# Kernel optimization log

Hardware: AMD Instinct MI355X
Metric: run time of the kernel (lower is better)

The kernel has to match this reference:

```python
"""One inference step of a hybrid decoder layer (Hymba-style parallel head groups):
macaron half-step SwiGLU FFN -> parallel [RWKV-7 time mixing | RetNet retention] head groups
-> macaron half-step SwiGLU FFN, every sub-layer wrapped in sandwich RMSNorm.

Inputs:
  x_prompt  (BATCH, SEQ, D_MODEL)          new sequences, positions 0..SEQ-1
  x_sample  (DEC_BATCH, DEC_SEQ, D_MODEL)  new tokens at positions PAST_LEN..PAST_LEN+DEC_SEQ-1
  state_shift (DEPTH, DEC_BATCH, D_MODEL)               last normalised mixer-input row (token shift)
  state_wkv   (DEPTH, DEC_BATCH, H_A, HEAD_A, HEAD_A)   RWKV-7 matrix state [value, key]
  state_ret   (DEPTH, DEC_BATCH, H_R, HEAD_R, HEAD_R)   retention state [key, value]
  weights (leading DEPTH axis).
Output tuple:
  (y_prompt (BATCH,SEQ,D_MODEL), y_sample (DEC_BATCH,DEC_SEQ,D_MODEL),
   shift_prompt (DEPTH,BATCH,D_MODEL), wkv_prompt (DEPTH,BATCH,H_A,HEAD_A,HEAD_A),
   ret_prompt (DEPTH,BATCH,H_R,HEAD_R,HEAD_R),
   shift_sample (DEPTH,DEC_BATCH,D_MODEL), wkv_sample (DEPTH,DEC_BATCH,H_A,HEAD_A,HEAD_A),
   ret_sample (DEPTH,DEC_BATCH,H_R,HEAD_R,HEAD_R))
"""
import jax, jax.numpy as jnp
from jax import lax


D_MODEL = 1024
BATCH = 8
SEQ = 2048
DEPTH = 1
DEC_BATCH = 128
DEC_SEQ = 4
PAST_LEN = 16384

D_MIX = D_MODEL
D_A = D_MIX // 2
HEAD_A = 64
H_A = D_A // HEAD_A
D_R = D_MIX - D_A
H_R = 4
HEAD_R = D_R // H_R
LORA_W = 64
LORA_A = 64
LORA_G = 128
D_FF = 2816
RET_CHUNK = 128
ROPE_BASE = 10000.0
EPS = 1e-6
GN_EPS_A = 64e-5
GN_EPS_R = 1e-5
N_SHIFT = 3 * D_A + LORA_W + LORA_A + LORA_G
N_COLS = N_SHIFT + 4 * D_R


def rms_norm(x, g):
    xf = x.astype(jnp.float32)
    y = xf * lax.rsqrt(jnp.mean(xf * xf, axis=-1, keepdims=True) + EPS)
    return (y * g.astype(jnp.float32)).astype(x.dtype)


def swiglu(h, wg, wu, wd):
    return (jax.nn.silu(h @ wg) * (h @ wu)) @ wd


def head_norm(y, eps):
    mu = jnp.mean(y, axis=-1, keepdims=True)
    var = jnp.mean(jnp.square(y - mu), axis=-1, keepdims=True)
    yn = (y - mu) * lax.rsqrt(var + eps)
    return yn.reshape(y.shape[0], y.shape[1], -1)


def rope(x, pos):
    half = x.shape[-1] // 2
    inv = ROPE_BASE ** (-jnp.arange(half, dtype=jnp.float32) / half)
    ang = pos.astype(jnp.float32)[:, None] * inv[None, :]
    cos = jnp.cos(ang)[None, :, None, :]
    sin = jnp.sin(ang)[None, :, None, :]
    x1, x2 = x[..., :half], x[..., half:]
    return jnp.concatenate([x1 * cos - x2 * sin, x1 * sin + x2 * cos], axis=-1)


def rwkv7_group(mixed, s0, w0, w2, a0, a2, g2, k_k, k_a, r_k, lnx_w, lnx_b):
    B, T, _ = mixed.shape
    f = mixed.astype(jnp.float32)
    o1, o2, o3 = D_A, 2 * D_A, 3 * D_A
    o4, o5 = o3 + LORA_W, o3 + LORA_W + LORA_A
    r, k, v = f[..., :o1], f[..., o1:o2], f[..., o2:o3]
    wd, ad, gd = f[..., o3:o4], f[..., o4:o5], f[..., o5:]
    w = -jax.nn.softplus(-(w0 + jnp.tanh(wd) @ w2)) - 0.5
    decay = jnp.exp(-jnp.exp(w))
    a = jax.nn.sigmoid(a0 + ad @ a2)
    g = jax.nn.sigmoid(gd) @ g2
    hd = lambda t: t.reshape(B, T, H_A, HEAD_A)
    kk = hd(k * k_k)
    kk = kk / jnp.maximum(jnp.sqrt(jnp.sum(kk * kk, axis=-1, keepdims=True)), 1e-12)
    k = k * (1.0 + (a - 1.0) * k_a)
    rh, kh, vh = hd(r), hd(k), hd(v)
    a_vec = -kk
    b_vec = kk * hd(a)
    xs = tuple(t.transpose(1, 0, 2, 3) for t in (rh, hd(decay), kh, vh, a_vec, b_vec))

    def step(S, inp):
        r_t, w_t, k_t, v_t, a_t, b_t = inp
        sa = jnp.einsum('bhij,bhj->bhi', S, a_t)
        S = S * w_t[:, :, None, :] + sa[..., None] * b_t[:, :, None, :] + v_t[..., None] * k_t[:, :, None, :]
        y = jnp.einsum('bhij,bhj->bhi', S, r_t)
        return S, y

    S, ys = lax.scan(step, s0.astype(jnp.float32), xs)
    ys = ys.transpose(1, 0, 2, 3)
    y = head_norm(ys, GN_EPS_A) * lnx_w + lnx_b
    bonus = (jnp.sum(rh * kh * r_k, axis=-1, keepdims=True) * vh).reshape(B, T, D_A)
    y = (y + bonus) * g
    return y.astype(mixed.dtype), S


def retention_chunked(q, k, v, s0):
    B, T, H, D = q.shape
    C = min(RET_CHUNK, T)
    n = T // C
    lg = jnp.log1p(-jnp.exp2(-5.0 - jnp.arange(H, dtype=jnp.float32)))
    idx = jnp.arange(C, dtype=jnp.float32)
    diff = idx[:, None] - idx[None, :]
    dmask = jnp.where(diff >= 0, jnp.exp(lg[:, None, None] * jnp.maximum(diff, 0.0)), 0.0)
    q_dec = jnp.exp(lg[:, None] * (idx + 1.0))
    k_dec = jnp.exp(lg[:, None] * (C - 1.0 - idx))
    c_dec = jnp.exp(lg * C)

    def to_chunks(t):
        return t.reshape(B, n, C, H, D).transpose(1, 0, 3, 2, 4)

    def step(S, inp):
        qc, kc, vc = inp
        inner = jnp.einsum('bhid,bhjd->bhij', qc, kc) * dmask
        y = jnp.einsum('bhij,bhje->bhie', inner, vc) + jnp.einsum('bhid,bhde->bhie', qc * q_dec[..., None], S)
        S = S * c_dec[:, None, None] + jnp.einsum('bhjd,bhje->bhde', kc * k_dec[..., None], vc)
        return S, y

    S, ys = lax.scan(step, s0.astype(jnp.float32), (to_chunks(q), to_chunks(k), to_chunks(v)))
    y = ys.transpose(1, 0, 3, 2, 4).reshape(B, T, H, D)
    return y, S


def retention_group(pr, s0, pos, gn_w):
    B, T, _ = pr.shape
    f = pr.astype(jnp.float32)
    hd = lambda t: t.reshape(B, T, H_R, HEAD_R)
    q = rope(hd(f[..., :D_R]), pos)
    k = rope(hd(f[..., D_R:2 * D_R]), pos) * (HEAD_R ** -0.5)
    v = hd(f[..., 2 * D_R:3 * D_R])
    g = f[..., 3 * D_R:]
    y, S = retention_chunked(q, k, v, s0)
    y = head_norm(y, GN_EPS_R) * gn_w
    y = jax.nn.silu(g) * y
    return y.astype(pr.dtype), S


def hybrid_layer(x, prev_h, wkv0, ret0, pos, p):
    (norm_g, f1g, f1u, f1d, w_in, mu, w0, w2, a0, a2, g2, k_k, k_a, r_k,
     lnx_w, lnx_b, gn_w, w_out, f2g, f2u, f2d) = p
    x = x + 0.5 * rms_norm(swiglu(rms_norm(x, norm_g[0]), f1g, f1u, f1d), norm_g[1])
    h = rms_norm(x, norm_g[2])
    h_ext = jnp.concatenate([prev_h[:, None, :].astype(h.dtype), h], axis=1)
    ps = h_ext @ w_in[:, :N_SHIFT]
    cur, prv = ps[:, 1:], ps[:, :-1]
    mixed = cur + (prv - cur) * mu
    ya, wkv_new = rwkv7_group(mixed, wkv0, w0, w2, a0, a2, g2, k_k, k_a, r_k, lnx_w, lnx_b)
    pr = h @ w_in[:, N_SHIFT:]
    yr, ret_new = retention_group(pr, ret0, pos, gn_w)
    mix = jnp.concatenate([ya, yr], axis=-1) @ w_out
    x = x + rms_norm(mix, norm_g[3])
    x = x + 0.5 * rms_norm(swiglu(rms_norm(x, norm_g[4]), f2g, f2u, f2d), norm_g[5])
    return x, h[:, -1], wkv_new, ret_new


def setup_inputs(seed: int = 0) -> dict:
    key = jax.random.key(seed)
    ks = jax.random.split(key, 26)
    nrm = lambda k, shape, s: s * jax.random.normal(k, shape, jnp.float32)
    return {
        'x_prompt': nrm(ks[0], (BATCH, SEQ, D_MODEL), 1.0),
        'x_sample': nrm(ks[1], (DEC_BATCH, DEC_SEQ, D_MODEL), 1.0),
        'state_shift': nrm(ks[2], (DEPTH, DEC_BATCH, D_MODEL), 1.0),
        'state_wkv': nrm(ks[3], (DEPTH, DEC_BATCH, H_A, HEAD_A, HEAD_A), 0.3),
        'state_ret': nrm(ks[4], (DEPTH, DEC_BATCH, H_R, HEAD_R, HEAD_R), 1.0),
        'norm_g': 1.0 + nrm(ks[5], (DEPTH, 6, D_MODEL), 0.05),
        'ffn1_wg': nrm(ks[6], (DEPTH, D_MODEL, D_FF), D_MODEL ** -0.5),
        'ffn1_wu': nrm(ks[7], (DEPTH, D_MODEL, D_FF), D_MODEL ** -0.5),
        'ffn1_wd': nrm(ks[8], (DEPTH, D_FF, D_MODEL), D_FF ** -0.5),
        'w_in': nrm(ks[9], (DEPTH, D_MODEL, N_COLS), D_MODEL ** -0.5),
        'mu_shift': jax.random.uniform(ks[10], (DEPTH, N_SHIFT), jnp.float32),
        'w0': jnp.linspace(-5.0, 0.5, D_A, dtype=jnp.float32)[None, :] + nrm(ks[11], (DEPTH, D_A), 0.1),
        'w2': nrm(ks[12], (DEPTH, LORA_W, D_A), LORA_W ** -0.5),
        'a0': nrm(ks[13], (DEPTH, D_A), 0.1),
        'a2': nrm(ks[14], (DEPTH, LORA_A, D_A), LORA_A ** -0.5),
        'g2': nrm(ks[15], (DEPTH, LORA_G, D_A), LORA_G ** -0.5),
        'k_k': 0.85 + nrm(ks[16], (DEPTH, D_A), 0.05),
        'k_a': 1.0 + nrm(ks[17], (DEPTH, D_A), 0.05),
        'r_k': nrm(ks[18], (DEPTH, H_A, HEAD_A), 0.1),
        'lnx_w': 1.0 + nrm(ks[19], (DEPTH, D_A), 0.05),
        'lnx_b': nrm(ks[20], (DEPTH, D_A), 0.02),
        'ret_gn_w': 1.0 + nrm(ks[21], (DEPTH, D_R), 0.05),
        'w_out': nrm(ks[22], (DEPTH, D_MIX, D_MODEL), D_MIX ** -0.5),
        'ffn2_wg': nrm(ks[23], (DEPTH, D_MODEL, D_FF), D_MODEL ** -0.5),
        'ffn2_wu': nrm(ks[24], (DEPTH, D_MODEL, D_FF), D_MODEL ** -0.5),
        'ffn2_wd': nrm(ks[25], (DEPTH, D_FF, D_MODEL), D_FF ** -0.5),
    }


def reference(x_prompt, x_sample, state_shift, state_wkv, state_ret, norm_g, ffn1_wg, ffn1_wu, ffn1_wd,
              w_in, mu_shift, w0, w2, a0, a2, g2, k_k, k_a, r_k, lnx_w, lnx_b, ret_gn_w, w_out,
              ffn2_wg, ffn2_wu, ffn2_wd):
    Bp, Tp, _ = x_prompt.shape
    Ts = x_sample.shape[1]
    pos_p = jnp.arange(Tp, dtype=jnp.int32)
    pos_s = PAST_LEN + jnp.arange(Ts, dtype=jnp.int32)
    yp, ys = x_prompt, x_sample
    sh_p, wk_p, rt_p, sh_s, wk_s, rt_s = [], [], [], [], [], []
    for l in range(DEPTH):
        p = (norm_g[l], ffn1_wg[l], ffn1_wu[l], ffn1_wd[l], w_in[l], mu_shift[l], w0[l], w2[l], a0[l],
             a2[l], g2[l], k_k[l], k_a[l], r_k[l], lnx_w[l], lnx_b[l], ret_gn_w[l], w_out[l],
             ffn2_wg[l], ffn2_wu[l], ffn2_wd[l])
        zero_shift = jnp.zeros((Bp, D_MODEL), x_prompt.dtype)
        zero_wkv = jnp.zeros((Bp, H_A, HEAD_A, HEAD_A), jnp.float32)
        zero_ret = jnp.zeros((Bp, H_R, HEAD_R, HEAD_R), jnp.float32)
        yp, a1, b1, c1 = hybrid_layer(yp, zero_shift, zero_wkv, zero_ret, pos_p, p)
        ys, a2_, b2, c2 = hybrid_layer(ys, state_shift[l], state_wkv[l], state_ret[l], pos_s, p)
        sh_p.append(a1); wk_p.append(b1); rt_p.append(c1)
        sh_s.append(a2_); wk_s.append(b2); rt_s.append(c2)
    shift_prompt = jnp.stack(sh_p)
    wkv_prompt = jnp.stack(wk_p)
    ret_prompt = jnp.stack(rt_p)
    shift_sample = jnp.stack(sh_s)
    wkv_sample = jnp.stack(wk_s)
    ret_sample = jnp.stack(rt_s)
    return (yp, ys, shift_prompt, wkv_prompt, ret_prompt, shift_sample, wkv_sample, ret_sample)
```

## Files before the change

### kernel.hip

```cpp
#include <hip/hip_runtime.h>
#include <hip/hip_cooperative_groups.h>
#include <cstdio>
#include <cstdint>
namespace cg = cooperative_groups;

__device__ __forceinline__ int fresh_tid() { int t = threadIdx.x; asm volatile("" : "+v"(t)); return t; }
namespace pg8 {
#define PG8_LAS __attribute__((address_space(3)))
typedef unsigned short bf16_t;
typedef short bf16x8 __attribute__((ext_vector_type(8)));
typedef float f32x4 __attribute__((ext_vector_type(4)));
typedef unsigned u32x4 __attribute__((ext_vector_type(4)));
typedef unsigned u32x2 __attribute__((ext_vector_type(2)));
constexpr int BM = 256, BK = 64, HALF = 128, HTB = HALF * BK * 2, STAGE_BYTES = 8 * HTB, NXCD = 8, WGM = 8;

__host__ __device__ __forceinline__ int lds_byte(int r, int c) { const int st = (r >> 4) * 2 + (c >> 5), rr = r & 15, cc = c & 31, ob = rr * 64 + cc * 2; return st * 1024 + (ob ^ (((ob >> 9) & 1) << 5)); }
__host__ __device__ __forceinline__ void stage_rc(int b, int& R, int& C) { const int st = b / 1024, sb = b % 1024, swz = sb ^ (((sb >> 9) & 1) << 5); R = (st >> 1) * 16 + swz / 64; C = (st & 1) * 32 + (swz % 64) / 2; }
__host__ __device__ __forceinline__ int perm32(int rho) { const int n = rho >> 4, i = rho & 15; return 8 * (i >> 2) + 4 * n + (i & 3); }

struct Unit { int pm, pn; };
struct Gemm { const bf16_t* A; const bf16_t* Bt; int M, N, K; };

struct StaticOrder {
    int nM, nN, nwg, G, c;
    __host__ __device__ void init(int M, int N, int G_, int c_) { nM = M / BM; nN = N / BM; nwg = nM * nN; G = G_; c = c_; }
    __host__ __device__ bool next(int i, Unit& u) const {
        const long L = (long)i * G + c; if (L >= nwg) return false;
        int wgid = (int)L; { const int q = nwg / NXCD, r = nwg % NXCD, xcd = wgid % NXCD, off = wgid / NXCD; wgid = (xcd < r ? xcd * (q + 1) : r * (q + 1) + (xcd - r) * q) + off; }
        const int nig = WGM * nN, gid = wgid / nig, fm = gid * WGM, gsz = (nM - fm) < WGM ? (nM - fm) : WGM;
        u.pm = fm + ((wgid % nig) % gsz); u.pn = (wgid % nig) / gsz; return true;
    }
    __device__ __forceinline__ void a_ready(const Unit&) const {}
    __device__ __forceinline__ void done(const Unit&) const {}
};

__device__ __forceinline__ unsigned cvt_pk_bf16(float lo, float hi) { unsigned r; asm volatile("v_cvt_pk_bf16_f32 %0, %1, %2" : "=v"(r) : "v"(lo), "v"(hi)); return r; }

struct EpiF32 {
    static constexpr bool PERM = false;
    float* C; int ldc;
    __device__ __forceinline__ void operator()(const f32x4 (&acc)[2][2][4][2], const Unit& u, int wr, int wc, int fr, int fq) const {
        const int row0 = u.pm * BM + wr * 64 + fr, col0 = u.pn * BM + wc * 32 + 4 * fq;
#pragma unroll
        for (int ai = 0; ai < 2; ++ai)
#pragma unroll
            for (int m = 0; m < 4; ++m) { float* rowp = C + (size_t)(row0 + ai * HALF + m * 16) * ldc + col0;
#pragma unroll
                for (int bj = 0; bj < 2; ++bj)
#pragma unroll
                    for (int n = 0; n < 2; ++n) *(f32x4*)(rowp + bj * HALF + n * 16) = acc[ai][bj][m][n]; }
    }
};
struct EpiBf16 {
    static constexpr bool PERM = true;
    bf16_t* O; int ldc;
    __device__ __forceinline__ void operator()(const f32x4 (&acc)[2][2][4][2], const Unit& u, int wr, int wc, int fr, int fq) const {
        const int row0 = u.pm * BM + wr * 64 + fr; const int col0 = u.pn * BM + wc * 32 + 8 * fq;
#pragma unroll
        for (int ai = 0; ai < 2; ++ai)
#pragma unroll
            for (int m = 0; m < 4; ++m) { bf16_t* rowp = O + (size_t)(row0 + ai * HALF + m * 16) * ldc + col0;
#pragma unroll
                for (int bj = 0; bj < 2; ++bj) { const f32x4 v0 = acc[ai][bj][m][0], v1 = acc[ai][bj][m][1];
                    u32x4 w; w.x = cvt_pk_bf16(v0[0], v0[1]); w.y = cvt_pk_bf16(v0[2], v0[3]); w.z = cvt_pk_bf16(v1[0], v1[1]); w.w = cvt_pk_bf16(v1[2], v1[3]);
                    *(u32x4*)(rowp + bj * HALF) = w; } }
    }
};
__device__ __forceinline__ float silu_f(float x) { return x / (1.0f + __expf(-x)); }
struct EpiSwiGLU {
    static constexpr bool PERM = true;
    bf16_t* O; int ldc;
    __device__ __forceinline__ void operator()(const f32x4 (&acc)[2][2][4][2], const Unit& u, int wr, int wc, int fr, int fq) const {
        const int row0 = u.pm * BM + wr * 64 + fr; const int col0 = u.pn * HALF + wc * 32 + 8 * fq;
#pragma unroll
        for (int ai = 0; ai < 2; ++ai)
#pragma unroll
            for (int m = 0; m < 4; ++m) { bf16_t* rowp = O + (size_t)(row0 + ai * HALF + m * 16) * ldc + col0;
                float o[8];
#pragma unroll
                for (int n = 0; n < 2; ++n)
#pragma unroll
                    for (int j = 0; j < 4; ++j) o[n * 4 + j] = silu_f(acc[ai][0][m][n][j]) * acc[ai][1][m][n][j];
                u32x4 w; w.x = cvt_pk_bf16(o[0], o[1]); w.y = cvt_pk_bf16(o[2], o[3]); w.z = cvt_pk_bf16(o[4], o[5]); w.w = cvt_pk_bf16(o[6], o[7]);
                *(u32x4*)rowp = w; }
    }
};
struct EpiLora {
    static constexpr bool PERM = true;
    bf16_t* OMD; bf16_t* ASIG; bf16_t* G; const float* w0; const float* a0;
    template <int KIND> __device__ __forceinline__ void body(const f32x4 (&acc)[2][2][4][2], bf16_t* O, const float* bias, int row0, int ch0) const {
#pragma unroll
        for (int bj = 0; bj < 2; ++bj)
#pragma unroll
            for (int ai = 0; ai < 2; ++ai)
#pragma unroll
                for (int m = 0; m < 4; ++m) { bf16_t* rowp = O + (size_t)(row0 + ai * HALF + m * 16) * 512 + ch0 + bj * HALF;
                    float o[8];
#pragma unroll
                    for (int n = 0; n < 2; ++n)
#pragma unroll
                        for (int j = 0; j < 4; ++j) { float v = acc[ai][bj][m][n][j];
                            if (KIND == 0) { v += bias[ch0 + bj * HALF + n * 4 + j]; const float nv = -v; const float sp = fmaxf(nv, 0.f) + __logf(1.0f + __expf(-fabsf(nv)));
                                const float e = __expf(-sp - 0.5f);
                                float p = 1.0f / 40320.0f; p = -1.0f / 5040.0f + e * p; p = 1.0f / 720.0f + e * p; p = -1.0f / 120.0f + e * p; p = 1.0f / 24.0f + e * p; p = -1.0f / 6.0f + e * p; p = 0.5f + e * p; p = 1.0f - e * p;
                                v = e * p; }
                            else if (KIND == 1) { v += bias[ch0 + bj * HALF + n * 4 + j]; v = 1.0f / (1.0f + __expf(-v)); }
                            o[n * 4 + j] = v; }
                    u32x4 w; w.x = cvt_pk_bf16(o[0], o[1]); w.y = cvt_pk_bf16(o[2], o[3]); w.z = cvt_pk_bf16(o[4], o[5]); w.w = cvt_pk_bf16(o[6], o[7]);
                    *(u32x4*)rowp = w; __builtin_amdgcn_sched_barrier(0); }
    }
    __device__ __forceinline__ void operator()(const f32x4 (&acc)[2][2][4][2], const Unit& u, int wr, int wc, int fr, int fq) const {
        const int kind = u.pn >> 1;
        const int row0 = u.pm * BM + wr * 64 + fr; const int ch0 = (u.pn & 1) * BM + wc * 32 + 8 * fq;
        if (kind == 0) body<0>(acc, OMD, w0, row0, ch0); else if (kind == 1) body<1>(acc, ASIG, a0, row0, ch0); else body<2>(acc, G, a0, row0, ch0);
    }
};

template <class Epi, class Sched>
__device__ __forceinline__ void gemm_phase(PG8_LAS unsigned char* lds, const Gemm g, const Sched& S, const Epi& E) {
    const int tid = fresh_tid(), wid = __builtin_amdgcn_readfirstlane(tid >> 6), lane = tid & 63, wr = wid >> 2, wc = wid & 3, fr = lane & 15, fq = lane >> 4;
    const int K = g.K, nt = K / BK;
    unsigned voffA[2], voffB[2];
#pragma unroll
    for (int i = 0; i < 2; ++i) { int R, C; stage_rc(tid * 16 + i * 8192, R, C); const int Rb = Epi::PERM ? ((R & ~31) + perm32(R & 31)) : R;
        voffA[i] = (unsigned)(R * K + C) * 2u; voffB[i] = (unsigned)(Rb * K + C) * 2u; }
    const size_t kstep = (size_t)(BK * 2);
    const size_t hstep = (size_t)HALF * K * 2;
    const size_t tstep = 2 * hstep;
    const unsigned ldsw = (unsigned)wid * 1024u;
    const int aoff = lds_byte(wr * 64 + fr, fq * 8), boff = lds_byte(wc * 32 + fr, fq * 8);
#define PG8_SA(b, h) (((b) * 2 + (h)) * HTB)
#define PG8_SB(b, h) ((4 + (b) * 2 + (h)) * HTB)
#define PG8_STAGE(bufoff, gbase, voff) do { _Pragma("unroll") for (int _i = 0; _i < 2; ++_i) \
        __builtin_amdgcn_global_load_lds((const unsigned*)((const char*)(gbase) + (voff)[_i]), (PG8_LAS unsigned*)(lds + (bufoff) + ldsw + _i * 8192), 16, 0, 0); } while (0)
#define PG8_LDA(dst, b, h) do { _Pragma("unroll") for (int m = 0; m < 4; ++m) _Pragma("unroll") for (int k = 0; k < 2; ++k) dst[m][k] = *(const PG8_LAS bf16x8*)(lds + PG8_SA(b, h) + aoff + m * 2048 + k * 1024); } while (0)
#define PG8_LDB(dst, b, h) do { _Pragma("unroll") for (int n = 0; n < 2; ++n) _Pragma("unroll") for (int k = 0; k < 2; ++k) dst[n][k] = *(const PG8_LAS bf16x8*)(lds + PG8_SB(b, h) + boff + n * 2048 + k * 1024); } while (0)
#define PG8_MMA(ai, bj, At, Bt) do { __builtin_amdgcn_s_setprio(1); _Pragma("unroll") for (int m = 0; m < 4; ++m) _Pragma("unroll") for (int n = 0; n < 2; ++n) _Pragma("unroll") for (int k = 0; k < 2; ++k) \
        acc[ai][bj][m][n] = __builtin_amdgcn_mfma_f32_16x16x32_bf16(Bt[n][k], At[m][k], acc[ai][bj][m][n], 0, 0, 0); __builtin_amdgcn_s_setprio(0); } while (0)
#define PG8_WAIT_V(n) asm volatile("s_waitcnt vmcnt(" #n ")" ::: "memory")
#define PG8_WAIT_L(n) asm volatile("s_waitcnt lgkmcnt(" #n ")" ::: "memory")
#define PG8_BAR __builtin_amdgcn_s_barrier()
#define PG8_SCHED __builtin_amdgcn_sched_barrier(0)
    Unit cur, nxt; int ui = 0;
    if (!S.next(0, cur)) return;
    f32x4 acc[2][2][4][2];
#pragma unroll
    for (int a = 0; a < 2; ++a)
#pragma unroll
        for (int b = 0; b < 2; ++b)
#pragma unroll
            for (int m = 0; m < 4; ++m)
#pragma unroll
                for (int n = 0; n < 2; ++n) acc[a][b][m][n] = (f32x4){0.f, 0.f, 0.f, 0.f};
    bf16x8 At[4][2], B0[2][2], B1[2][2];
    const char* cA = (const char*)g.A + (size_t)cur.pm * tstep; const char* cB = (const char*)g.Bt + (size_t)cur.pn * tstep;
    S.a_ready(cur);
    PG8_STAGE(PG8_SB(0, 0), cB, voffB); PG8_STAGE(PG8_SA(0, 0), cA, voffA); PG8_STAGE(PG8_SB(0, 1), cB + hstep, voffB); PG8_STAGE(PG8_SA(0, 1), cA + hstep, voffA);
    if (wr == 1) PG8_BAR;
    PG8_WAIT_V(4); PG8_BAR;
    PG8_STAGE(PG8_SB(1, 0), cB + kstep, voffB); PG8_STAGE(PG8_SA(1, 0), cA + kstep, voffA); PG8_STAGE(PG8_SB(1, 1), cB + hstep + kstep, voffB);
    PG8_WAIT_V(6); PG8_BAR;
    for (;;) {
        const bool has_next = S.next(ui + 1, nxt);
        const char* nA = has_next ? (const char*)g.A + (size_t)nxt.pm * tstep : cA; const char* nB = has_next ? (const char*)g.Bt + (size_t)nxt.pn * tstep : cB;
        for (int t = 0; t < nt; t += 2) {
            const bool last = (t == nt - 2);
            const char* a1 = cA + (size_t)(t + 1) * kstep;
            const char* a2 = last ? nA : cA + (size_t)(t + 2) * kstep; const char* b2 = last ? nB : cB + (size_t)(t + 2) * kstep;
            const char* a3 = a2 + kstep; const char* b3 = b2 + kstep;
            if (last && has_next) S.a_ready(nxt);
            PG8_LDB(B0, 0, 0); PG8_SCHED; PG8_LDA(At, 0, 0); PG8_STAGE(PG8_SA(1, 1), a1 + hstep, voffA);
            PG8_WAIT_L(8); PG8_BAR; PG8_WAIT_L(0); PG8_MMA(0, 0, At, B0); PG8_BAR; PG8_SCHED;
            PG8_LDB(B1, 0, 1); PG8_STAGE(PG8_SB(0, 0), b2, voffB);
            PG8_BAR; PG8_WAIT_L(0); PG8_MMA(0, 1, At, B1); PG8_BAR;
            PG8_LDA(At, 0, 1); PG8_STAGE(PG8_SA(0, 0), a2, voffA);
            PG8_BAR; PG8_WAIT_L(0); PG8_MMA(1, 0, At, B0); PG8_BAR; PG8_SCHED;
            PG8_STAGE(PG8_SB(0, 1), b2 + hstep, voffB);
            PG8_WAIT_V(6); PG8_BAR; PG8_MMA(1, 1, At, B1); PG8_BAR;
            PG8_LDB(B0, 1, 0); PG8_SCHED; PG8_LDA(At, 1, 0); PG8_STAGE(PG8_SA(0, 1), a2 + hstep, voffA);
            PG8_WAIT_L(8); PG8_BAR; PG8_WAIT_L(0); PG8_MMA(0, 0, At, B0); PG8_BAR; PG8_SCHED;
            PG8_LDB(B1, 1, 1); PG8_STAGE(PG8_SB(1, 0), b3, voffB);
            PG8_BAR; PG8_WAIT_L(0); PG8_MMA(0, 1, At, B1); PG8_BAR;
            PG8_LDA(At, 1, 1); PG8_STAGE(PG8_SA(1, 0), a3, voffA);
            PG8_BAR; PG8_WAIT_L(0); PG8_MMA(1, 0, At, B0); PG8_BAR; PG8_SCHED;
            PG8_STAGE(PG8_SB(1, 1), b3 + hstep, voffB);
            PG8_WAIT_V(6); PG8_BAR; PG8_MMA(1, 1, At, B1); PG8_BAR;
        }
        E(acc, cur, wr, wc, fr, fq); S.done(cur);
        if (!has_next) break;
#pragma unroll
        for (int a = 0; a < 2; ++a)
#pragma unroll
            for (int b = 0; b < 2; ++b)
#pragma unroll
                for (int m = 0; m < 4; ++m)
#pragma unroll
                    for (int n = 0; n < 2; ++n) acc[a][b][m][n] = (f32x4){0.f, 0.f, 0.f, 0.f};
        cur = nxt; cA = nA; cB = nB; ++ui;
    }
    PG8_WAIT_V(0);
    if (wr == 0) PG8_BAR;
    PG8_BAR;
#undef PG8_SA
#undef PG8_SB
#undef PG8_STAGE
#undef PG8_LDA
#undef PG8_LDB
#undef PG8_MMA
#undef PG8_WAIT_V
#undef PG8_WAIT_L
#undef PG8_BAR
#undef PG8_SCHED
}
}

using pg8::bf16_t; using pg8::f32x4; using pg8::bf16x8; using pg8::u32x4; using pg8::u32x2;
#define LAS __attribute__((address_space(3)))

constexpr int D = 1024, DFF = 2816, NGU = 5632, NCOLS = 3840;
constexpr int MP = 16384, MS = 512, MT = 16896, MIN_ = 17152;
constexpr int LDS_BYTES = 147456;
constexpr size_t O_SHP = 17301504, O_WKP = O_SHP + 8192, O_RTP = O_WKP + 262144, O_SHS = O_RTP + 524288, O_WKS = O_SHS + 131072, O_RTS = O_WKS + 4194304;
constexpr size_t WS_ROPE = 4096;
constexpr size_t WS_WL   = WS_ROPE + 1050624;
constexpr size_t WS_WOUT = WS_WL + 786432;
constexpr size_t WS_WIN  = WS_WOUT + 2097152;
constexpr size_t WS_WGU  = WS_WIN + 7864320;
constexpr size_t WS_WD   = WS_WGU + 11534336;
constexpr size_t WS_XN   = WS_WD + 5767168;
constexpr size_t WS_BIG  = WS_XN + 35127296;
constexpr size_t WS_FO   = WS_BIG + 95158272;
constexpr size_t WS_YS   = WS_BIG + 131727360;
constexpr size_t WS_LA   = WS_YS + 17301504;
constexpr size_t WS_OMD  = WS_BIG + 164364288;
constexpr size_t WS_ASIG = WS_OMD + 17301504;
constexpr size_t WS_END  = WS_ASIG + 17301504;
static_assert(WS_LA + 8650752 <= WS_OMD, "mixer overlays");
static_assert(WS_END <= 268435456, "workspace");

struct Params {
    const float *x_prompt, *x_sample, *state_shift, *state_wkv, *state_ret, *norm_g, *f1g, *f1u, *f1d, *w_in, *mu, *w0, *w2, *a0, *a2, *g2, *k_k, *k_a, *r_k, *lnx_w, *lnx_b, *gn_w, *w_out, *f2g, *f2u, *f2d;
    float* out; unsigned char* ws;
};
#define CAS __attribute__((address_space(4)))
typedef const CAS Params& PR;

__device__ __forceinline__ float bf2f(unsigned b) { return __uint_as_float(b << 16); }
__device__ __forceinline__ bf16_t f2bf(float f) { unsigned u = __float_as_uint(f); u += 0x7FFFu + ((u >> 16) & 1u); return (bf16_t)(u >> 16); }
__device__ __forceinline__ float lo_bf(unsigned x) { return __uint_as_float(x << 16); }
__device__ __forceinline__ float hi_bf(unsigned x) { return __uint_as_float(x & 0xffff0000u); }
__device__ __forceinline__ float wave_sum(float v) {
#pragma unroll
    for (int o = 32; o > 0; o >>= 1) v += __shfl_xor(v, o, 64);
    return v; }
template <int CTRL> __device__ __forceinline__ float dppf(float v) { return __int_as_float(__builtin_amdgcn_update_dpp(0, __float_as_int(v), CTRL, 0xF, 0xF, false)); }
__device__ __forceinline__ float row16_sum(float v) { v += dppf<0xB1>(v); v += dppf<0x4E>(v); v += dppf<0x141>(v); v += dppf<0x140>(v); return v; }
__device__ __forceinline__ float quad_sum(float v) { v += dppf<0xB1>(v); v += dppf<0x4E>(v); return v; }
__device__ __forceinline__ float sigmoid_f(float x) { return 1.0f / (1.0f + __expf(-x)); }

__device__ __forceinline__ int prev_row(int r) {
    if (r < MP) return (r & 2047) == 0 ? -1 : r - 1;
    const int s = r - MP; return (s & 3) == 0 ? MT + (s >> 2) : r - 1;
}

__device__ __forceinline__ void tconv_tile(const float* __restrict__ W, int K, int N, bf16_t* __restrict__ Bt, int mode, int tile, LAS float* t) {
    const int nkt = K / 64; const int kt = tile % nkt, nt = tile / nkt; const int k0 = kt * 64, n0 = nt * 64;
    const int brow0 = mode == 0 ? n0 : ((n0 >> 7) * 256 + (n0 & 127) + (mode == 2 ? 128 : 0));
    const int tid = fresh_tid();
#pragma unroll
    for (int e = 0; e < 8; ++e) { const int idx = e * 512 + tid, r = idx >> 6, c = idx & 63; t[r * 65 + c] = W[(size_t)(k0 + r) * N + n0 + c]; }
    __syncthreads();
#pragma unroll
    for (int e = 0; e < 4; ++e) { const int idx = e * 512 + tid, n = idx >> 5, kp = idx & 31;
        const unsigned w = pg8::cvt_pk_bf16(t[(2 * kp) * 65 + n], t[(2 * kp + 1) * 65 + n]);
        *(unsigned*)(Bt + (size_t)(brow0 + n) * K + k0 + 2 * kp) = w; }
    __syncthreads();
}
__device__ __forceinline__ void ffn_weights(const float* wg, const float* wu, const float* wd, unsigned char* ws, LAS float* t) {
    for (int i = blockIdx.x; i < 2112; i += gridDim.x) {
        if (i < 704) tconv_tile(wg, 1024, DFF, (bf16_t*)(ws + WS_WGU), 1, i, t);
        else if (i < 1408) tconv_tile(wu, 1024, DFF, (bf16_t*)(ws + WS_WGU), 2, i - 704, t);
        else tconv_tile(wd, DFF, 1024, (bf16_t*)(ws + WS_WD), 0, i - 1408, t);
    }
}

__device__ __forceinline__ void rows_phase(PR P, const int mode) {
    const int tid = fresh_tid(); const int lane = tid & 63; const int gw = blockIdx.x * 8 + (tid >> 6), nw = gridDim.x * 8;
    const float* FO = (const float*)(P.ws + WS_FO); bf16_t* XN = (bf16_t*)(P.ws + WS_XN);
    const float* gpost = P.norm_g + (mode == 1 ? 1 : (mode == 2 ? 3 : 5)) * 1024;
    const float* gnext = P.norm_g + (mode == 0 ? 0 : (mode == 1 ? 2 : 4)) * 1024;
    const float scale = mode == 2 ? 1.0f : 0.5f;
    for (int row = gw; row < MT; row += nw) {
        const float* xin = mode <= 1 ? (row < MP ? P.x_prompt + (size_t)row * 1024 : P.x_sample + (size_t)(row - MP) * 1024) : P.out + (size_t)row * 1024;
        float4 xv[4];
#pragma unroll
        for (int q = 0; q < 4; ++q) xv[q] = *(const float4*)(xin + (q * 64 + lane) * 4);
        if (mode != 0) {
            float4 fo[4]; float ss = 0.f;
#pragma unroll
            for (int q = 0; q < 4; ++q) { fo[q] = *(const float4*)(FO + (size_t)row * 1024 + (q * 64 + lane) * 4); ss += fo[q].x * fo[q].x + fo[q].y * fo[q].y + fo[q].z * fo[q].z + fo[q].w * fo[q].w; }
            ss = wave_sum(ss); const float r = rsqrtf(ss * (1.0f / 1024.0f) + 1e-6f) * scale;
#pragma unroll
            for (int q = 0; q < 4; ++q) { const float4 g = *(const float4*)(gpost + (q * 64 + lane) * 4);
                xv[q].x += fo[q].x * r * g.x; xv[q].y += fo[q].y * r * g.y; xv[q].z += fo[q].z * r * g.z; xv[q].w += fo[q].w * r * g.w;
                *(float4*)(P.out + (size_t)row * 1024 + (q * 64 + lane) * 4) = xv[q]; }
            if (mode == 3) continue;
        }
        float ss2 = 0.f;
#pragma unroll
        for (int q = 0; q < 4; ++q) ss2 += xv[q].x * xv[q].x + xv[q].y * xv[q].y + xv[q].z * xv[q].z + xv[q].w * xv[q].w;
        ss2 = wave_sum(ss2); const float r2 = rsqrtf(ss2 * (1.0f / 1024.0f) + 1e-6f);
        float* sh = nullptr;
        if (mode == 1) { if (row < MP) { if ((row & 2047) == 2047) sh = P.out + O_SHP + (size_t)(row >> 11) * 1024; } else { const int s = row - MP; if ((s & 3) == 3) sh = P.out + O_SHS + (size_t)(s >> 2) * 1024; } }
#pragma unroll
        for (int q = 0; q < 4; ++q) { const float4 g = *(const float4*)(gnext + (q * 64 + lane) * 4);
            float4 hv; hv.x = xv[q].x * r2 * g.x; hv.y = xv[q].y * r2 * g.y; hv.z = xv[q].z * r2 * g.z; hv.w = xv[q].w * r2 * g.w;
            u32x2 w; w.x = pg8::cvt_pk_bf16(hv.x, hv.y); w.y = pg8::cvt_pk_bf16(hv.z, hv.w);
            *(u32x2*)(XN + (size_t)row * 1024 + (q * 64 + lane) * 4) = w;
            if (sh) *(float4*)(sh + (q * 64 + lane) * 4) = hv; }
    }
}

__device__ __forceinline__ void p0_prologue(PR P, LAS float* ldsf) {
    const int tid = fresh_tid(); const size_t gt = (size_t)blockIdx.x * 512 + tid, nth = (size_t)gridDim.x * 512;
    { float* rc = (float*)(P.ws + WS_ROPE); float* rs = rc + 2052 * 64;
      for (size_t i = gt; i < 2052 * 64; i += nth) { const int p = (int)(i >> 6), f = (int)(i & 63); const int pos = p < 2048 ? p : 16384 + (p - 2048);
          double inv = 1.0; for (int q = 0; q < f; ++q) inv *= 0.8659643233600653;
          const double ang = (double)pos * inv; const double n = rint(ang * 0.15915494309189535); const double r = ang - n * 6.283185307179586;
          const double r2 = r * r; double s = 0.0, c = 0.0;
          for (int k = 14; k >= 0; --k) { s = s * (-r2 / (double)((2 * k + 2) * (2 * k + 3))) + 1.0; c = c * (-r2 / (double)((2 * k + 1) * (2 * k + 2))) + 1.0; }
          rc[i] = (float)c; rs[i] = (float)(s * r); } }
    { bf16_t* Wl = (bf16_t*)(P.ws + WS_WL);
      for (size_t i = gt; i < 1536 * 256; i += nth) { const int n = (int)(i >> 8), k = (int)(i & 255); float v = 0.f;
          if (n < 512) { if (k < 64) v = P.w2[k * 512 + n]; } else if (n < 1024) { if (k >= 64 && k < 128) v = P.a2[(k - 64) * 512 + (n - 512)]; } else { if (k >= 128) v = P.g2[(k - 128) * 512 + (n - 1024)]; }
          Wl[i] = f2bf(v); } }
    { bf16_t* XN = (bf16_t*)(P.ws + WS_XN);
      for (size_t i = gt; i < 256 * 1024; i += nth) { const int r = (int)(i >> 10); XN[(size_t)MT * 1024 + i] = r < 128 ? f2bf(P.state_shift[i]) : (bf16_t)0; } }
    ffn_weights(P.f1g, P.f1u, P.f1d, P.ws, ldsf);
    for (int i = blockIdx.x; i < 1216; i += gridDim.x) {
        if (i < 960) tconv_tile(P.w_in, 1024, NCOLS, (bf16_t*)(P.ws + WS_WIN), 0, i, ldsf);
        else tconv_tile(P.w_out, 1024, 1024, (bf16_t*)(P.ws + WS_WOUT), 0, i - 960, ldsf);
    }
    rows_phase(P, 0);
}

__device__ __forceinline__ void lora_prep(PR P) {
    const int tid = fresh_tid(); const int lane = tid & 63; const int gw = blockIdx.x * 8 + (tid >> 6), nw = gridDim.x * 8;
    const bf16_t* PS = (const bf16_t*)(P.ws + WS_BIG); bf16_t* LA = (bf16_t*)(P.ws + WS_LA);
    const float4 mu = *(const float4*)(P.mu + 1536 + lane * 4); const int kind = lane >> 4;
    for (int row = gw; row < MT; row += nw) {
        const u32x2 c = *(const u32x2*)(PS + (size_t)row * NCOLS + 1536 + lane * 4); const int pr = prev_row(row);
        u32x2 p = (u32x2){0u, 0u}; if (pr >= 0) p = *(const u32x2*)(PS + (size_t)pr * NCOLS + 1536 + lane * 4);
        float v[4]; const float cu[4] = {lo_bf(c.x), hi_bf(c.x), lo_bf(c.y), hi_bf(c.y)}, pv[4] = {lo_bf(p.x), hi_bf(p.x), lo_bf(p.y), hi_bf(p.y)}, m4[4] = {mu.x, mu.y, mu.z, mu.w};
#pragma unroll
        for (int j = 0; j < 4; ++j) { float x = cu[j] + (pv[j] - cu[j]) * m4[j];
            if (kind == 0) x = 1.0f - 2.0f / (__expf(2.0f * x) + 1.0f); else if (kind >= 2) x = sigmoid_f(x);
            v[j] = x; }
        u32x2 w; w.x = pg8::cvt_pk_bf16(v[0], v[1]); w.y = pg8::cvt_pk_bf16(v[2], v[3]);
        *(u32x2*)(LA + (size_t)row * 256 + lane * 4) = w;
    }
}

template <bool SAMPLE>
__device__ __forceinline__ void rwkv_unit(PR P, LAS float* lds, const int b, const int h, const int half) {
    constexpr int T = SAMPLE ? 4 : 2048, TC = SAMPLE ? 4 : 32, NCH = T / TC;
    const int tid = fresh_tid(), lane = tid & 63, wid = tid >> 6;
    const bf16_t* PS = (const bf16_t*)(P.ws + WS_BIG); const bf16_t* OMD = (const bf16_t*)(P.ws + WS_OMD); const bf16_t* ASIG = (const bf16_t*)(P.ws + WS_ASIG);
    bf16_t* YS = (bf16_t*)(P.ws + WS_YS);
    const int row_base = SAMPLE ? MP + b * 4 : b * 2048;
    const int ltok = tid >> 4, lcg = tid & 15; const bool lact = ltok < TC; const int hch = h * 64 + lcg * 4;
    const float4 mur = *(const float4*)(P.mu + hch), muk = *(const float4*)(P.mu + 512 + hch), muv = *(const float4*)(P.mu + 1024 + hch);
    const float4 kk4 = *(const float4*)(P.k_k + hch), ka4 = *(const float4*)(P.k_a + hch);
    const int irow = half * 32 + wid * 4 + (lane >> 4), j0 = (lane & 15) * 4;
    float S0 = 0.f, S1 = 0.f, S2 = 0.f, S3 = 0.f;
    float* sout = P.out + (SAMPLE ? O_WKS : O_WKP) + ((size_t)(b * 8 + h) * 64 + irow) * 64 + j0;
    if (SAMPLE) { const float4 s = *(const float4*)(P.state_wkv + ((size_t)(b * 8 + h) * 64 + irow) * 64 + j0); S0 = s.x; S1 = s.y; S2 = s.z; S3 = s.w; }
    LAS float* buf0 = lds; LAS float* buf1 = lds + TC * 384;
    u32x2 cr, ck, cv, pr, pk, pv, co, ca;
#define RW_LOAD(c) do { if (lact) { const int t_ = (c) * TC + ltok; const int row_ = row_base + t_; const int prow_ = SAMPLE ? (t_ == 0 ? MT + b : row_ - 1) : row_ - 1; \
        const bf16_t* cp_ = PS + (size_t)row_ * NCOLS + hch; cr = *(const u32x2*)cp_; ck = *(const u32x2*)(cp_ + 512); cv = *(const u32x2*)(cp_ + 1024); \
        if (SAMPLE || t_ > 0) { const bf16_t* pp_ = PS + (size_t)prow_ * NCOLS + hch; pr = *(const u32x2*)pp_; pk = *(const u32x2*)(pp_ + 512); pv = *(const u32x2*)(pp_ + 1024); } \
        else { pr = (u32x2){0u, 0u}; pk = pr; pv = pr; } \
        co = *(const u32x2*)(OMD + (size_t)row_ * 512 + hch); ca = *(const u32x2*)(ASIG + (size_t)row_ * 512 + hch); } } while (0)
#define RW_MIX(cu, pv_, m) ((cu) + ((pv_) - (cu)) * (m))
#define RW_PROC(dst) do { if (lact) { LAS float* d_ = (dst) + ltok * 384 + lcg * 4; \
        f32x4 r_, k_, v_, o_, a_; \
        r_[0] = RW_MIX(lo_bf(cr.x), lo_bf(pr.x), mur.x); r_[1] = RW_MIX(hi_bf(cr.x), hi_bf(pr.x), mur.y); r_[2] = RW_MIX(lo_bf(cr.y), lo_bf(pr.y), mur.z); r_[3] = RW_MIX(hi_bf(cr.y), hi_bf(pr.y), mur.w); \
        k_[0] = RW_MIX(lo_bf(ck.x), lo_bf(pk.x), muk.x); k_[1] = RW_MIX(hi_bf(ck.x), hi_bf(pk.x), muk.y); k_[2] = RW_MIX(lo_bf(ck.y), lo_bf(pk.y), muk.z); k_[3] = RW_MIX(hi_bf(ck.y), hi_bf(pk.y), muk.w); \
        v_[0] = RW_MIX(lo_bf(cv.x), lo_bf(pv.x), muv.x); v_[1] = RW_MIX(hi_bf(cv.x), hi_bf(pv.x), muv.y); v_[2] = RW_MIX(lo_bf(cv.y), lo_bf(pv.y), muv.z); v_[3] = RW_MIX(hi_bf(cv.y), hi_bf(pv.y), muv.w); \
        o_[0] = lo_bf(co.x); o_[1] = hi_bf(co.x); o_[2] = lo_bf(co.y); o_[3] = hi_bf(co.y); a_[0] = lo_bf(ca.x); a_[1] = hi_bf(ca.x); a_[2] = lo_bf(ca.y); a_[3] = hi_bf(ca.y); \
        f32x4 kk_; kk_[0] = k_[0] * kk4.x; kk_[1] = k_[1] * kk4.y; kk_[2] = k_[2] * kk4.z; kk_[3] = k_[3] * kk4.w; \
        float ss_ = kk_[0] * kk_[0] + kk_[1] * kk_[1] + kk_[2] * kk_[2] + kk_[3] * kk_[3]; ss_ = row16_sum(ss_); \
        const float inv_ = 1.0f / fmaxf(sqrtf(ss_), 1e-12f); kk_ = kk_ * inv_; \
        f32x4 kn_; kn_[0] = k_[0] * (1.0f + (a_[0] - 1.0f) * ka4.x); kn_[1] = k_[1] * (1.0f + (a_[1] - 1.0f) * ka4.y); kn_[2] = k_[2] * (1.0f + (a_[2] - 1.0f) * ka4.z); kn_[3] = k_[3] * (1.0f + (a_[3] - 1.0f) * ka4.w); \
        *(LAS f32x4*)(d_) = r_; *(LAS f32x4*)(d_ + 64) = o_; *(LAS f32x4*)(d_ + 128) = kn_; *(LAS f32x4*)(d_ + 192) = -kk_; *(LAS f32x4*)(d_ + 256) = kk_ * a_; *(LAS f32x4*)(d_ + 320) = v_; } } while (0)
    RW_LOAD(0); RW_PROC(buf0); __syncthreads();
    for (int c = 0; c < NCH; ++c) {
        LAS float* cur = (c & 1) ? buf1 : buf0; LAS float* nxt = (c & 1) ? buf0 : buf1;
        if (c + 1 < NCH) RW_LOAD(c + 1);
#pragma unroll 4
        for (int t = 0; t < TC; ++t) {
            const LAS float* q = cur + t * 384;
            const f32x4 r4 = *(const LAS f32x4*)(q + j0), o4 = *(const LAS f32x4*)(q + 64 + j0), k4 = *(const LAS f32x4*)(q + 128 + j0), a4 = *(const LAS f32x4*)(q + 192 + j0), b4 = *(const LAS f32x4*)(q + 256 + j0);
            const float vi = q[320 + irow];
            float sa = S0 * a4[0] + S1 * a4[1] + S2 * a4[2] + S3 * a4[3]; sa = row16_sum(sa);
            S0 = fmaf(vi, k4[0], fmaf(sa, b4[0], fmaf(-o4[0], S0, S0)));
            S1 = fmaf(vi, k4[1], fmaf(sa, b4[1], fmaf(-o4[1], S1, S1)));
            S2 = fmaf(vi, k4[2], fmaf(sa, b4[2], fmaf(-o4[2], S2, S2)));
            S3 = fmaf(vi, k4[3], fmaf(sa, b4[3], fmaf(-o4[3], S3, S3)));
            float y = S0 * r4[0] + S1 * r4[1] + S2 * r4[2] + S3 * r4[3]; y = row16_sum(y);
            if ((lane & 15) == 0) YS[(size_t)(row_base + c * TC + t) * 512 + h * 64 + irow] = f2bf(y);
        }
        if (c + 1 < NCH) RW_PROC(nxt);
        __syncthreads();
    }
    *(float4*)sout = make_float4(S0, S1, S2, S3);
#undef RW_LOAD
#undef RW_PROC
#undef RW_MIX
}

__device__ __forceinline__ void ret_sample_unit(PR P, LAS float* lds, const int b, const int h) {
    const int tid = fresh_tid(), lane = tid & 63, wid = tid >> 6;
    const bf16_t* PS = (const bf16_t*)(P.ws + WS_BIG); bf16_t* Y = (bf16_t*)(P.ws + WS_XN);
    const float* rc = (const float*)(P.ws + WS_ROPE); const float* rs = rc + 2052 * 64;
    LAS float* q = lds; LAS float* k = lds + 512; LAS float* v = lds + 1024; LAS float* Pm = lds + 1536; LAS float* y2p = lds + 1600; LAS float* red = lds + 1600 + 2048;
    const float lg2 = log2f(1.0f - exp2f(-5.0f - (float)h));
    const int row0 = MP + b * 4;
    { const int t = (tid & 255) >> 6, f = tid & 63; const bf16_t* src = PS + (size_t)(row0 + t) * NCOLS + 1792 + h * 128;
      if (tid < 256) { const float cs = rc[(2048 + t) * 64 + f], sn = rs[(2048 + t) * 64 + f];
          const float q1 = bf2f(src[f]), q2 = bf2f(src[f + 64]); q[t * 128 + f] = q1 * cs - q2 * sn; q[t * 128 + f + 64] = q1 * sn + q2 * cs;
          const float k1 = bf2f(src[512 + f]), k2 = bf2f(src[512 + f + 64]); k[t * 128 + f] = (k1 * cs - k2 * sn) * 0.08838834764831845f; k[t * 128 + f + 64] = (k1 * sn + k2 * cs) * 0.08838834764831845f; }
      else { v[t * 128 + f] = bf2f(src[1024 + f]); v[t * 128 + f + 64] = bf2f(src[1024 + f + 64]); } }
    __syncthreads();
    if (wid == 0) { const int pi = lane >> 4, pj = (lane >> 2) & 3, part = lane & 3; float s = 0.f;
        for (int d = part * 32; d < part * 32 + 32; ++d) s += q[pi * 128 + d] * k[pj * 128 + d];
        s = quad_sum(s); if (part == 0) Pm[pi * 4 + pj] = pi >= pj ? s * exp2f(lg2 * (float)(pi - pj)) : 0.f; }
    { const int e = tid & 127, dg = tid >> 7; const float c4 = exp2f(lg2 * 4.0f), g3 = exp2f(lg2 * 3.0f), g2_ = exp2f(lg2 * 2.0f), g1 = exp2f(lg2);
      const float v0 = v[e] * g3, v1 = v[128 + e] * g2_, v2 = v[256 + e] * g1, v3 = v[384 + e];
      const float* S0 = P.state_ret + ((size_t)(b * 4 + h) * 128) * 128 + e; float* So = P.out + O_RTS + ((size_t)(b * 4 + h) * 128) * 128 + e;
      float a0 = 0.f, a1 = 0.f, a2 = 0.f, a3 = 0.f;
#pragma unroll 4
      for (int d = dg * 32; d < dg * 32 + 32; ++d) { const float s = S0[(size_t)d * 128];
          a0 = fmaf(q[d], s, a0); a1 = fmaf(q[128 + d], s, a1); a2 = fmaf(q[256 + d], s, a2); a3 = fmaf(q[384 + d], s, a3);
          So[(size_t)d * 128] = s * c4 + k[d] * v0 + k[128 + d] * v1 + k[256 + d] * v2 + k[384 + d] * v3; }
      y2p[(dg * 4 + 0) * 128 + e] = a0; y2p[(dg * 4 + 1) * 128 + e] = a1; y2p[(dg * 4 + 2) * 128 + e] = a2; y2p[(dg * 4 + 3) * 128 + e] = a3; }
    __syncthreads();
    { const int i = tid >> 7, e = tid & 127;
      float y = (y2p[(0 + i) * 128 + e] + y2p[(4 + i) * 128 + e] + y2p[(8 + i) * 128 + e] + y2p[(12 + i) * 128 + e]) * exp2f(lg2 * (float)(i + 1));
#pragma unroll
      for (int j = 0; j < 4; ++j) y = fmaf(Pm[i * 4 + j], v[j * 128 + e], y);
      float s = wave_sum(y); if (lane == 0) red[wid] = s; __syncthreads();
      const float mean = (red[i * 2] + red[i * 2 + 1]) * (1.0f / 128.0f); const float dlt = y - mean;
      float s2 = wave_sum(dlt * dlt); if (lane == 0) red[8 + wid] = s2; __syncthreads();
      const float var = (red[8 + i * 2] + red[8 + i * 2 + 1]) * (1.0f / 128.0f);
      const float g = bf2f(PS[(size_t)(row0 + i) * NCOLS + 1792 + 1536 + h * 128 + e]);
      const float o = dlt * rsqrtf(var + 1e-5f) * P.gn_w[h * 128 + e] * (g / (1.0f + __expf(-g)));
      Y[(size_t)(row0 + i) * 1024 + 512 + h * 128 + e] = f2bf(o); }
    __syncthreads();
}

__device__ __forceinline__ void ret_prompt_unit(PR P, LAS unsigned char* lds, const int b, const int h) {
    constexpr int RS = 136, BUFE = 128 * RS;
    LAS bf16_t* QP = (LAS bf16_t*)lds; LAS bf16_t* KB = QP + BUFE; LAS bf16_t* VT = KB + BUFE; LAS bf16_t* ST = VT + BUFE;
    LAS float* YST = (LAS float*)lds;
    const int tid = fresh_tid(), lane = tid & 63, wid = tid >> 6, wr = wid >> 1, wc = wid & 1, fr = lane & 15, fq = lane >> 4;
    const bf16_t* PS = (const bf16_t*)(P.ws + WS_BIG); bf16_t* Y = (bf16_t*)(P.ws + WS_XN);
    const float* rc = (const float*)(P.ws + WS_ROPE); const float* rs = rc + 2052 * 64;
    const float lg2 = log2f(1.0f - exp2f(-5.0f - (float)h)); const float c_dec = exp2f(lg2 * 128.0f);
    f32x4 accS[2][4];
#pragma unroll
    for (int mt = 0; mt < 2; ++mt)
#pragma unroll
        for (int nt = 0; nt < 4; ++nt) accS[mt][nt] = (f32x4){0.f, 0.f, 0.f, 0.f};
    for (int i = tid; i < BUFE / 2; i += 512) ((LAS unsigned*)ST)[i] = 0u;
    float ri[2][4], cj[4];
#pragma unroll
    for (int mt = 0; mt < 2; ++mt)
#pragma unroll
        for (int j = 0; j < 4; ++j) ri[mt][j] = exp2f(lg2 * (float)(wr * 32 + mt * 16 + fq * 4 + j));
#pragma unroll
    for (int nt = 0; nt < 4; ++nt) cj[nt] = exp2f(-lg2 * (float)(wc * 64 + nt * 16 + fr));
    const float gam = exp2f(lg2), kd0 = exp2f(lg2 * (float)(127 - (tid >> 4))), g32 = exp2f(-32.0f * lg2);
    for (int n = 0; n < 16; ++n) {
        const int row0 = b * 2048 + n * 128;
        int tidv = tid; asm volatile("" : "+v"(tidv));
        unsigned kth[4][4]; float kd = kd0;
#pragma unroll
        for (int it = 0; it < 4; ++it) { const int idx = it * 512 + tidv, i = idx >> 4, f = (idx & 15) * 4;
            const bf16_t* src = PS + (size_t)(row0 + i) * NCOLS + 1792 + h * 128;
            const u32x2 q1 = *(const u32x2*)(src + f), q2 = *(const u32x2*)(src + 64 + f), k1 = *(const u32x2*)(src + 512 + f), k2 = *(const u32x2*)(src + 576 + f);
            const float4 cs = *(const float4*)(rc + (size_t)(n * 128 + i) * 64 + f), sn = *(const float4*)(rs + (size_t)(n * 128 + i) * 64 + f);
            const float c4[4] = {cs.x, cs.y, cs.z, cs.w}, s4[4] = {sn.x, sn.y, sn.z, sn.w};
            const float qa[4] = {lo_bf(q1.x), hi_bf(q1.x), lo_bf(q1.y), hi_bf(q1.y)}, qb[4] = {lo_bf(q2.x), hi_bf(q2.x), lo_bf(q2.y), hi_bf(q2.y)};
            const float ka[4] = {lo_bf(k1.x), hi_bf(k1.x), lo_bf(k1.y), hi_bf(k1.y)}, kb[4] = {lo_bf(k2.x), hi_bf(k2.x), lo_bf(k2.y), hi_bf(k2.y)};
            float qo1[4], qo2[4], ko1[4], ko2[4];
#pragma unroll
            for (int x = 0; x < 4; ++x) { qo1[x] = qa[x] * c4[x] - qb[x] * s4[x]; qo2[x] = qa[x] * s4[x] + qb[x] * c4[x];
                ko1[x] = (ka[x] * c4[x] - kb[x] * s4[x]) * 0.08838834764831845f; ko2[x] = (ka[x] * s4[x] + kb[x] * c4[x]) * 0.08838834764831845f; }
            u32x2 w; w.x = pg8::cvt_pk_bf16(qo1[0], qo1[1]); w.y = pg8::cvt_pk_bf16(qo1[2], qo1[3]); *(LAS u32x2*)(QP + i * RS + f) = w;
            w.x = pg8::cvt_pk_bf16(qo2[0], qo2[1]); w.y = pg8::cvt_pk_bf16(qo2[2], qo2[3]); *(LAS u32x2*)(QP + i * RS + 64 + f) = w;
            w.x = pg8::cvt_pk_bf16(ko1[0], ko1[1]); w.y = pg8::cvt_pk_bf16(ko1[2], ko1[3]); *(LAS u32x2*)(KB + i * RS + f) = w;
            w.x = pg8::cvt_pk_bf16(ko2[0], ko2[1]); w.y = pg8::cvt_pk_bf16(ko2[2], ko2[3]); *(LAS u32x2*)(KB + i * RS + 64 + f) = w;
            kth[it][0] = pg8::cvt_pk_bf16(ko1[0] * kd, ko1[1] * kd); kth[it][1] = pg8::cvt_pk_bf16(ko1[2] * kd, ko1[3] * kd);
            kth[it][2] = pg8::cvt_pk_bf16(ko2[0] * kd, ko2[1] * kd); kth[it][3] = pg8::cvt_pk_bf16(ko2[2] * kd, ko2[3] * kd); kd *= g32; if (it & 1) __builtin_amdgcn_sched_barrier(0); }
#pragma unroll
        for (int it = 0; it < 4; ++it) { const int idx = it * 512 + tidv, j = idx >> 4, e = (idx & 15) * 8;
            const u32x4 vv = *(const u32x4*)(PS + (size_t)(row0 + j) * NCOLS + 1792 + 1024 + h * 128 + e);
            LAS bf16_t* d = VT + e * RS + j;
            d[0] = (bf16_t)(vv.x & 0xffffu); d[RS] = (bf16_t)(vv.x >> 16); d[2 * RS] = (bf16_t)(vv.y & 0xffffu); d[3 * RS] = (bf16_t)(vv.y >> 16);
            d[4 * RS] = (bf16_t)(vv.z & 0xffffu); d[5 * RS] = (bf16_t)(vv.z >> 16); d[6 * RS] = (bf16_t)(vv.w & 0xffffu); d[7 * RS] = (bf16_t)(vv.w >> 16); }
        __syncthreads();
        f32x4 accP[2][4], accY[2][4];
#pragma unroll
        for (int mt = 0; mt < 2; ++mt)
#pragma unroll
            for (int nt = 0; nt < 4; ++nt) { accP[mt][nt] = (f32x4){0.f, 0.f, 0.f, 0.f}; accY[mt][nt] = (f32x4){0.f, 0.f, 0.f, 0.f}; }
#pragma unroll
        for (int ks = 0; ks < 4; ++ks) { bf16x8 aq[2];
#pragma unroll
            for (int mt = 0; mt < 2; ++mt) aq[mt] = *(const LAS bf16x8*)(QP + (wr * 32 + mt * 16 + fr) * RS + ks * 32 + fq * 8);
#pragma unroll
            for (int nt = 0; nt < 4; ++nt) { const bf16x8 bk = *(const LAS bf16x8*)(KB + (wc * 64 + nt * 16 + fr) * RS + ks * 32 + fq * 8), bs = *(const LAS bf16x8*)(ST + (wc * 64 + nt * 16 + fr) * RS + ks * 32 + fq * 8);
#pragma unroll
                for (int mt = 0; mt < 2; ++mt) { accP[mt][nt] = __builtin_amdgcn_mfma_f32_16x16x32_bf16(aq[mt], bk, accP[mt][nt], 0, 0, 0); accY[mt][nt] = __builtin_amdgcn_mfma_f32_16x16x32_bf16(aq[mt], bs, accY[mt][nt], 0, 0, 0); } }
            __builtin_amdgcn_sched_barrier(0); }
#pragma unroll
        for (int mt = 0; mt < 2; ++mt)
#pragma unroll
            for (int j = 0; j < 4; ++j) { const float qd = ri[mt][j] * gam;
#pragma unroll
                for (int nt = 0; nt < 4; ++nt) accY[mt][nt][j] *= qd; }
        __syncthreads();
#pragma unroll
        for (int mt = 0; mt < 2; ++mt)
#pragma unroll
            for (int nt = 0; nt < 4; ++nt)
#pragma unroll
                for (int j = 0; j < 4; ++j) { const int i = wr * 32 + mt * 16 + fq * 4 + j, jj = wc * 64 + nt * 16 + fr;
                    const float val = i >= jj ? accP[mt][nt][j] * ri[mt][j] * cj[nt] : 0.f; QP[i * RS + jj] = f2bf(val); }
#pragma unroll
        for (int it = 0; it < 4; ++it) { const int idx = it * 512 + tidv, j = idx >> 4, f = (idx & 15) * 4; LAS bf16_t* d = KB + f * RS + j;
            d[0] = (bf16_t)(kth[it][0] & 0xffffu); d[RS] = (bf16_t)(kth[it][0] >> 16); d[2 * RS] = (bf16_t)(kth[it][1] & 0xffffu); d[3 * RS] = (bf16_t)(kth[it][1] >> 16);
            LAS bf16_t* d2 = d + 64 * RS;
            d2[0] = (bf16_t)(kth[it][2] & 0xffffu); d2[RS] = (bf16_t)(kth[it][2] >> 16); d2[2 * RS] = (bf16_t)(kth[it][3] & 0xffffu); d2[3 * RS] = (bf16_t)(kth[it][3] >> 16); }
        __syncthreads();
#pragma unroll
        for (int mt = 0; mt < 2; ++mt)
#pragma unroll
            for (int nt = 0; nt < 4; ++nt) accS[mt][nt] = accS[mt][nt] * c_dec;
#pragma unroll
        for (int ks = 0; ks < 4; ++ks) { bf16x8 ap[2], av[2];
#pragma unroll
            for (int mt = 0; mt < 2; ++mt) { ap[mt] = *(const LAS bf16x8*)(QP + (wr * 32 + mt * 16 + fr) * RS + ks * 32 + fq * 8); av[mt] = *(const LAS bf16x8*)(VT + (wr * 32 + mt * 16 + fr) * RS + ks * 32 + fq * 8); }
#pragma unroll
            for (int nt = 0; nt < 4; ++nt) { const bf16x8 bv = *(const LAS bf16x8*)(VT + (wc * 64 + nt * 16 + fr) * RS + ks * 32 + fq * 8), bkt = *(const LAS bf16x8*)(KB + (wc * 64 + nt * 16 + fr) * RS + ks * 32 + fq * 8);
#pragma unroll
                for (int mt = 0; mt < 2; ++mt) { accY[mt][nt] = __builtin_amdgcn_mfma_f32_16x16x32_bf16(ap[mt], bv, accY[mt][nt], 0, 0, 0); accS[mt][nt] = __builtin_amdgcn_mfma_f32_16x16x32_bf16(av[mt], bkt, accS[mt][nt], 0, 0, 0); } }
            __builtin_amdgcn_sched_barrier(0); }
        __syncthreads();
#pragma unroll
        for (int mt = 0; mt < 2; ++mt)
#pragma unroll
            for (int nt = 0; nt < 4; ++nt)
#pragma unroll
                for (int j = 0; j < 4; ++j) { const int r = wr * 32 + mt * 16 + fq * 4 + j, c = wc * 64 + nt * 16 + fr;
                    ST[r * RS + c] = f2bf(accS[mt][nt][j]); YST[r * 132 + c] = accY[mt][nt][j]; }
        __syncthreads();
        { const int i = tidv >> 2, part = tidv & 3; float yv[32]; float s = 0.f;
#pragma unroll
          for (int x = 0; x < 8; ++x) { const f32x4 t4 = *(const LAS f32x4*)(YST + i * 132 + part * 32 + x * 4); yv[x * 4] = t4[0]; yv[x * 4 + 1] = t4[1]; yv[x * 4 + 2] = t4[2]; yv[x * 4 + 3] = t4[3]; s += t4[0] + t4[1] + t4[2] + t4[3]; }
          s = quad_sum(s); const float mean = s * (1.0f / 128.0f); float s2 = 0.f;
#pragma unroll
          for (int x = 0; x < 32; ++x) { yv[x] -= mean; s2 += yv[x] * yv[x]; }
          s2 = quad_sum(s2); const float rstd = rsqrtf(s2 * (1.0f / 128.0f) + 1e-5f);
          const bf16_t* gp = PS + (size_t)(row0 + i) * NCOLS + 1792 + 1536 + h * 128 + part * 32; const float* gw = P.gn_w + h * 128 + part * 32;
          bf16_t* yo = Y + (size_t)(row0 + i) * 1024 + 512 + h * 128 + part * 32;
#pragma unroll
          for (int x = 0; x < 4; ++x) { const u32x4 g4 = *(const u32x4*)(gp + x * 8); const float4 w0 = *(const float4*)(gw + x * 8), w1 = *(const float4*)(gw + x * 8 + 4);
              const float gg[8] = {lo_bf(g4.x), hi_bf(g4.x), lo_bf(g4.y), hi_bf(g4.y), lo_bf(g4.z), hi_bf(g4.z), lo_bf(g4.w), hi_bf(g4.w)}; const float ww[8] = {w0.x, w0.y, w0.z, w0.w, w1.x, w1.y, w1.z, w1.w};
              float o[8];
#pragma unroll
              for (int z = 0; z < 8; ++z) o[z] = yv[x * 8 + z] * rstd * ww[z] * (gg[z] / (1.0f + __expf(-gg[z])));
              u32x4 w; w.x = pg8::cvt_pk_bf16(o[0], o[1]); w.y = pg8::cvt_pk_bf16(o[2], o[3]); w.z = pg8::cvt_pk_bf16(o[4], o[5]); w.w = pg8::cvt_pk_bf16(o[6], o[7]);
              *(u32x4*)(yo + x * 8) = w; } }
        __syncthreads();
    }
#pragma unroll
    for (int mt = 0; mt < 2; ++mt)
#pragma unroll
        for (int nt = 0; nt < 4; ++nt)
#pragma unroll
            for (int j = 0; j < 4; ++j) { const int e = wr * 32 + mt * 16 + fq * 4 + j, d = wc * 64 + nt * 16 + fr;
                P.out[O_RTP + ((size_t)(b * 4 + h) * 128 + d) * 128 + e] = accS[mt][nt][j]; }
}

__device__ __forceinline__ void rwkv_post(PR P) {
    const int tid = fresh_tid(); const int lane = tid & 63; const int gw = blockIdx.x * 8 + (tid >> 6), nw = gridDim.x * 8;
    const bf16_t* PS = (const bf16_t*)(P.ws + WS_BIG); const bf16_t* ASIG = (const bf16_t*)(P.ws + WS_ASIG); const bf16_t* YS = (const bf16_t*)(P.ws + WS_YS);
    const bf16_t* G = (const bf16_t*)(P.ws + WS_WIN); bf16_t* Y = (bf16_t*)(P.ws + WS_XN);
    for (int task = gw; task < MT * 8; task += nw) { const int row = task >> 3, h = task & 7, ch = h * 64 + lane;
        const float ys = bf2f(YS[(size_t)row * 512 + ch]);
        const float mean = wave_sum(ys) * (1.0f / 64.0f); const float dl = ys - mean; const float var = wave_sum(dl * dl) * (1.0f / 64.0f);
        const float yn = dl * rsqrtf(var + 64e-5f) * P.lnx_w[ch] + P.lnx_b[ch];
        const bf16_t* cp = PS + (size_t)row * NCOLS + ch; const int pr = prev_row(row);
        float r = bf2f(cp[0]), k = bf2f(cp[512]), v = bf2f(cp[1024]); float pr_r = 0.f, pr_k = 0.f, pr_v = 0.f;
        if (pr >= 0) { const bf16_t* pp = PS + (size_t)pr * NCOLS + ch; pr_r = bf2f(pp[0]); pr_k = bf2f(pp[512]); pr_v = bf2f(pp[1024]); }
        r += (pr_r - r) * P.mu[ch]; k += (pr_k - k) * P.mu[512 + ch]; v += (pr_v - v) * P.mu[1024 + ch];
        const float a = bf2f(ASIG[(size_t)row * 512 + ch]); const float kn = k * (1.0f + (a - 1.0f) * P.k_a[ch]);
        const float bonus = wave_sum(r * kn * P.r_k[ch]) * v;
        const float g = bf2f(G[(size_t)row * 512 + ch]);
        Y[(size_t)row * 1024 + ch] = f2bf((yn + bonus) * g);
    }
}

__global__ void __launch_bounds__(512, 2) hymba_mega(Params P_unused) {
    extern __shared__ __attribute__((aligned(16))) unsigned char shm[];
    cg::grid_group grid = cg::this_grid();
    LAS unsigned char* lds = (LAS unsigned char*)shm; LAS float* ldsf = (LAS float*)shm;
    const int G = gridDim.x, bx = blockIdx.x;
    const CAS Params* kp = (const CAS Params*)__builtin_amdgcn_kernarg_segment_ptr();
#define P (*kp)
#define FRESH() asm volatile("" : "+s"(kp))
    unsigned char* ws = P.ws;
    bf16_t* XN = (bf16_t*)(ws + WS_XN); bf16_t* ACT = (bf16_t*)(ws + WS_BIG); float* FO = (float*)(ws + WS_FO); bf16_t* PS = (bf16_t*)(ws + WS_BIG);
    pg8::StaticOrder S;
#ifndef PHM
#define PHM 0xFFFF
#endif
#define PH(k) if ((PHM >> (k)) & 1)
    PH(0) p0_prologue(P, ldsf);
    grid.sync(); FRESH();
    PH(1) { pg8::Gemm g{XN, (const bf16_t*)(ws + WS_WGU), MT, NGU, 1024}; S.init(MT, NGU, G, bx); pg8::EpiSwiGLU E{ACT, DFF}; pg8::gemm_phase(lds, g, S, E); }
    grid.sync(); FRESH();
    PH(2) { pg8::Gemm g{ACT, (const bf16_t*)(ws + WS_WD), MT, 1024, DFF}; S.init(MT, 1024, G, bx); pg8::EpiF32 E{FO, 1024}; pg8::gemm_phase(lds, g, S, E); }
    grid.sync(); FRESH();
    PH(3) rows_phase(P, 1);
    grid.sync(); FRESH();
    PH(4) { pg8::Gemm g{XN, (const bf16_t*)(ws + WS_WIN), MIN_, NCOLS, 1024}; S.init(MIN_, NCOLS, G, bx); pg8::EpiBf16 E{PS, NCOLS}; pg8::gemm_phase(lds, g, S, E); }
    grid.sync(); FRESH();
    PH(5) lora_prep(P);
    grid.sync(); FRESH();
    PH(6) { pg8::Gemm g{(const bf16_t*)(ws + WS_LA), (const bf16_t*)(ws + WS_WL), MT, 1536, 256}; S.init(MT, 1536, G, bx);
      pg8::EpiLora E{(bf16_t*)(ws + WS_OMD), (bf16_t*)(ws + WS_ASIG), (bf16_t*)(ws + WS_WIN), P.w0, P.a0}; pg8::gemm_phase(lds, g, S, E); }
    grid.sync(); FRESH();
    PH(7) for (int u = bx; u < 160; u += G) {
#ifndef NO_RWKVP
        if (u < 128) rwkv_unit<false>(P, ldsf, u >> 4, (u >> 1) & 7, u & 1);
#endif
#ifndef NO_RETP
        if (u >= 128) ret_prompt_unit(P, lds, (u - 128) >> 2, (u - 128) & 3);
#endif
    }
    PH(14) { const int sb0 = G > 192 ? 160 : 0;
      for (int u = bx - sb0; u >= 0 && u < 2560; u += G - sb0) { if (u < 2048) rwkv_unit<true>(P, ldsf, u >> 4, (u >> 1) & 7, u & 1); else ret_sample_unit(P, ldsf, (u - 2048) >> 2, (u - 2048) & 3); } }
    grid.sync(); FRESH();
    PH(8) rwkv_post(P);
    grid.sync(); FRESH();
    PH(9) { pg8::Gemm g{XN, (const bf16_t*)(ws + WS_WOUT), MT, 1024, 1024}; S.init(MT, 1024, G, bx); pg8::EpiF32 E{FO, 1024}; pg8::gemm_phase(lds, g, S, E); }
    grid.sync(); FRESH();
    PH(10) { ffn_weights(P.f2g, P.f2u, P.f2d, ws, ldsf);
    rows_phase(P, 2); }
    grid.sync(); FRESH();
    PH(11) { pg8::Gemm g{XN, (const bf16_t*)(ws + WS_WGU), MT, NGU, 1024}; S.init(MT, NGU, G, bx); pg8::EpiSwiGLU E{ACT, DFF}; pg8::gemm_phase(lds, g, S, E); }
    grid.sync(); FRESH();
    PH(12) { pg8::Gemm g{ACT, (const bf16_t*)(ws + WS_WD), MT, 1024, DFF}; S.init(MT, 1024, G, bx); pg8::EpiF32 E{FO, 1024}; pg8::gemm_phase(lds, g, S, E); }
    grid.sync(); FRESH();
    PH(13) rows_phase(P, 3);
}

extern "C" void kernel_launch(void* const* d_in, const int* in_sizes, int n_in, void* d_out, int out_size, void* d_ws, size_t ws_size, hipStream_t stream) {
    static int grid = 0;
    if (grid == 0) {
        if (n_in != 26 || ws_size < WS_END) { fprintf(stderr, "kernel_launch: unexpected n_in %d or ws_size %zu (< %zu)\n", n_in, ws_size, (size_t)WS_END); grid = -1; return; }
        int dev = 0, cus = 0, per_cu = 0;
        hipGetDevice(&dev); hipDeviceGetAttribute(&cus, hipDeviceAttributeMultiprocessorCount, dev);
        hipFuncSetAttribute((const void*)hymba_mega, hipFuncAttributeMaxDynamicSharedMemorySize, LDS_BYTES);
        hipOccupancyMaxActiveBlocksPerMultiprocessor(&per_cu, (const void*)hymba_mega, 512, LDS_BYTES);
        if (per_cu < 1) { fprintf(stderr, "kernel_launch: occupancy query says %d blocks/CU\n", per_cu); per_cu = 1; }
        grid = cus * per_cu; if (grid > 256) grid = 256;
        fprintf(stderr, "kernel_launch: cus %d per_cu %d grid %d ws %zu\n", cus, per_cu, grid, ws_size);
    }
    if (grid < 0) return;
    Params p{};
    const float** pp = (const float**)&p;
    for (int i = 0; i < 26; ++i) pp[i] = (const float*)d_in[i];
    p.out = (float*)d_out; p.ws = (unsigned char*)d_ws;
    void* args[] = {&p};
    hipError_t e = hipLaunchCooperativeKernel((const void*)hymba_mega, dim3(grid), dim3(512), args, LDS_BYTES, stream);
    if (e != hipSuccess) fprintf(stderr, "cooperative launch failed: %s (grid %d)\n", hipGetErrorString(e), grid);
}
```

Measured before the change: 1.887 ms.

## Replace cooperative grid.sync with hierarchical per-XCD atomic barrier and vectorize rwkv_post

Replaces most grid.sync calls with a custom two-level barrier: blocks first arrive on a per-XCD counter, then the last arriver of each XCD arrives on a top-level counter, with spin-sleep and a timeout escape. This aims to cut cross-die contention and latency of full grid barriers between the many phases. rwkv_post is rewritten so each lane handles 4 channels with vector loads and row16 DPP reductions instead of 64-lane shuffle reductions, and wave_sum uses DPP plus readlane. It also derives thread IDs from mbcnt and adds repetition macros for profiling; the barrier's correctness depends on memory fences and the timeout path, which could silently break ordering.

```diff
diff --git a/kernel.hip b/kernel.hip
--- a/kernel.hip
+++ b/kernel.hip
@@ -4,7 +4,7 @@
 #include <cstdint>
 namespace cg = cooperative_groups;
 
-__device__ __forceinline__ int fresh_tid() { int t = threadIdx.x; asm volatile("" : "+v"(t)); return t; }
+__device__ __forceinline__ int fresh_tid(int wv) { int l; asm volatile("v_mbcnt_lo_u32_b32 %0, -1, 0\n\tv_mbcnt_hi_u32_b32 %0, -1, %0" : "=v"(l)); return wv * 64 + l; }
 namespace pg8 {
 #define PG8_LAS __attribute__((address_space(3)))
 typedef unsigned short bf16_t;
@@ -117,8 +117,8 @@
 };
 
 template <class Epi, class Sched>
-__device__ __forceinline__ void gemm_phase(PG8_LAS unsigned char* lds, const Gemm g, const Sched& S, const Epi& E) {
-    const int tid = fresh_tid(), wid = __builtin_amdgcn_readfirstlane(tid >> 6), lane = tid & 63, wr = wid >> 2, wc = wid & 3, fr = lane & 15, fq = lane >> 4;
+__device__ __forceinline__ void gemm_phase(PG8_LAS unsigned char* lds, const Gemm g, const Sched& S, const Epi& E, const int wv) {
+    const int tid = fresh_tid(wv), wid = __builtin_amdgcn_readfirstlane(tid >> 6), lane = tid & 63, wr = wid >> 2, wc = wid & 3, fr = lane & 15, fq = lane >> 4;
     const int K = g.K, nt = K / BK;
     unsigned voffA[2], voffB[2];
 #pragma unroll
@@ -221,7 +221,7 @@
 constexpr int MP = 16384, MS = 512, MT = 16896, MIN_ = 17152;
 constexpr int LDS_BYTES = 147456;
 constexpr size_t O_SHP = 17301504, O_WKP = O_SHP + 8192, O_RTP = O_WKP + 262144, O_SHS = O_RTP + 524288, O_WKS = O_SHS + 131072, O_RTS = O_WKS + 4194304;
-constexpr size_t WS_ROPE = 4096;
+constexpr size_t WS_ROPE = 16384;
 constexpr size_t WS_WL   = WS_ROPE + 1050624;
 constexpr size_t WS_WOUT = WS_WL + 786432;
 constexpr size_t WS_WIN  = WS_WOUT + 2097152;
@@ -249,24 +249,84 @@
 __device__ __forceinline__ bf16_t f2bf(float f) { unsigned u = __float_as_uint(f); u += 0x7FFFu + ((u >> 16) & 1u); return (bf16_t)(u >> 16); }
 __device__ __forceinline__ float lo_bf(unsigned x) { return __uint_as_float(x << 16); }
 __device__ __forceinline__ float hi_bf(unsigned x) { return __uint_as_float(x & 0xffff0000u); }
-__device__ __forceinline__ float wave_sum(float v) {
-#pragma unroll
-    for (int o = 32; o > 0; o >>= 1) v += __shfl_xor(v, o, 64);
-    return v; }
 template <int CTRL> __device__ __forceinline__ float dppf(float v) { return __int_as_float(__builtin_amdgcn_update_dpp(0, __float_as_int(v), CTRL, 0xF, 0xF, false)); }
 __device__ __forceinline__ float row16_sum(float v) { v += dppf<0xB1>(v); v += dppf<0x4E>(v); v += dppf<0x141>(v); v += dppf<0x140>(v); return v; }
+__device__ __forceinline__ float wave_sum(float v) { v = row16_sum(v); const int i = __float_as_int(v);
+    return __int_as_float(__builtin_amdgcn_readlane(i, 0)) + __int_as_float(__builtin_amdgcn_readlane(i, 16)) + __int_as_float(__builtin_amdgcn_readlane(i, 32)) + __int_as_float(__builtin_amdgcn_readlane(i, 48)); }
 __device__ __forceinline__ float quad_sum(float v) { v += dppf<0xB1>(v); v += dppf<0x4E>(v); return v; }
 __device__ __forceinline__ float sigmoid_f(float x) { return 1.0f / (1.0f + __expf(-x)); }
+
+
+#define XB_TMO      128
+#define XB_XCNT(j)  (256  + 64 * (j))
+#define XB_XSUB(j)  (1280 + 64 * (j))
+#define XB_XGEN(j)  (2304 + 64 * (j))
+#define XB_TOP      3328
+#define XB_TOPGEN   3392
+#define XCD_BAR_WORDS 3456
+#define XB_SPIN_CAP (1u << 18)
+__device__ __forceinline__ unsigned xb_ld(unsigned* p)              { return __hip_atomic_load(p, __ATOMIC_RELAXED, __HIP_MEMORY_SCOPE_AGENT); }
+__device__ __forceinline__ unsigned xb_add(unsigned* p, unsigned v) { return __hip_atomic_fetch_add(p, v, __ATOMIC_RELAXED, __HIP_MEMORY_SCOPE_AGENT); }
+__device__ __forceinline__ unsigned xb_xcc_id() { return (unsigned)__builtin_amdgcn_s_getreg((3 << 11) | 20) & 0xFu; }
+#define XB_SPIN(cond, bar) do { unsigned _sp = 0; while (cond) { __builtin_amdgcn_s_sleep(1); \
+    if ((++_sp & 255u) == 0u) { if (xb_ld(&(bar)[XB_TMO])) break; if (_sp > XB_SPIN_CAP) { atomicAdd(&(bar)[XB_TMO], 1u); break; } } } } while (0)
+struct XcdBarrier { unsigned* bar; unsigned x; volatile LAS unsigned* st; };
+__device__ __forceinline__ XcdBarrier xcd_barrier_post(unsigned* bar, volatile LAS unsigned* st) {
+    XcdBarrier b; b.bar = bar; b.x = xb_xcc_id(); b.st = st;
+    return b;
+}
+__device__ __forceinline__ void xcd_barrier_complete(unsigned* bar, unsigned x, unsigned& nloc, unsigned& nx) {
+    const unsigned G = gridDim.x * gridDim.y * gridDim.z;
+    unsigned sum, cnt, mine, sp = 0u;
+    for (;;) {
+        sum = 0u; cnt = 0u; mine = 0u;
+#pragma unroll
+        for (unsigned j = 0; j < 16; ++j) { const unsigned c = xb_ld(&bar[XB_XCNT(j)]); sum += c; cnt += (c > 0u) ? 1u : 0u; mine = (j == x) ? c : mine; }
+        if (sum == G) break;
+        __builtin_amdgcn_s_sleep(1);
+        if ((++sp & 255u) == 0u) { if (xb_ld(&bar[XB_TMO])) break; if (sp > XB_SPIN_CAP) { atomicAdd(&bar[XB_TMO], 1u); break; } }
+    }
+    nloc = mine > 0u ? mine : 1u; nx = cnt > 0u ? cnt : 1u;
+}
+__device__ __forceinline__ void xcd_barrier(unsigned* barw, volatile LAS unsigned* stw, const int wv) {
+    XcdBarrier b; b.bar = barw; b.x = xb_xcc_id(); b.st = stw;
+    asm volatile("s_waitcnt vmcnt(0)" ::: "memory");
+    __syncthreads();
+    if (fresh_tid(wv) == 0) {
+        unsigned* bar = b.bar;
+        __builtin_amdgcn_s_waitcnt(0);
+        unsigned nloc = b.st[0], nx = b.st[1];
+        if (nloc == 0u) { xcd_barrier_complete(bar, b.x, nloc, nx); b.st[0] = nloc; b.st[1] = nx; }
+        const unsigned old = xb_add(&bar[XB_XSUB(b.x)], 1u);
+        const unsigned gen = old / nloc;
+        if (old + 1u == (gen + 1u) * nloc) {
+            __builtin_amdgcn_fence(__ATOMIC_RELEASE, "agent");
+            asm volatile("s_waitcnt vmcnt(0)" ::: "memory");
+            const unsigned og = xb_add(&bar[XB_TOP], 1u);
+            const unsigned tg = og / nx;
+            if (og + 1u == (tg + 1u) * nx) xb_add(&bar[XB_TOPGEN], 1u);
+            else XB_SPIN(xb_ld(&bar[XB_TOPGEN]) == tg, bar);
+            __builtin_amdgcn_fence(__ATOMIC_ACQUIRE, "agent");
+            xb_add(&bar[XB_XGEN(b.x)], 1u);
+            asm volatile("s_waitcnt vmcnt(0)" ::: "memory");
+        } else {
+            XB_SPIN(xb_ld(&bar[XB_XGEN(b.x)]) == gen, bar);
+            __builtin_amdgcn_fence(__ATOMIC_ACQUIRE, "agent");
+            asm volatile("s_waitcnt vmcnt(0)" ::: "memory");
+        }
+    }
+    __syncthreads();
+}
 
 __device__ __forceinline__ int prev_row(int r) {
     if (r < MP) return (r & 2047) == 0 ? -1 : r - 1;
     const int s = r - MP; return (s & 3) == 0 ? MT + (s >> 2) : r - 1;
 }
 
-__device__ __forceinline__ void tconv_tile(const float* __restrict__ W, int K, int N, bf16_t* __restrict__ Bt, int mode, int tile, LAS float* t) {
+__device__ __forceinline__ void tconv_tile(const float* __restrict__ W, int K, int N, bf16_t* __restrict__ Bt, int mode, int tile, LAS float* t, const int wv) {
     const int nkt = K / 64; const int kt = tile % nkt, nt = tile / nkt; const int k0 = kt * 64, n0 = nt * 64;
     const int brow0 = mode == 0 ? n0 : ((n0 >> 7) * 256 + (n0 & 127) + (mode == 2 ? 128 : 0));
-    const int tid = fresh_tid();
+    const int tid = fresh_tid(wv);
 #pragma unroll
     for (int e = 0; e < 8; ++e) { const int idx = e * 512 + tid, r = idx >> 6, c = idx & 63; t[r * 65 + c] = W[(size_t)(k0 + r) * N + n0 + c]; }
     __syncthreads();
@@ -276,16 +336,16 @@
         *(unsigned*)(Bt + (size_t)(brow0 + n) * K + k0 + 2 * kp) = w; }
     __syncthreads();
 }
-__device__ __forceinline__ void ffn_weights(const float* wg, const float* wu, const float* wd, unsigned char* ws, LAS float* t) {
+__device__ __forceinline__ void ffn_weights(const float* wg, const float* wu, const float* wd, unsigned char* ws, LAS float* t, const int wv) {
     for (int i = blockIdx.x; i < 2112; i += gridDim.x) {
-        if (i < 704) tconv_tile(wg, 1024, DFF, (bf16_t*)(ws + WS_WGU), 1, i, t);
-        else if (i < 1408) tconv_tile(wu, 1024, DFF, (bf16_t*)(ws + WS_WGU), 2, i - 704, t);
-        else tconv_tile(wd, DFF, 1024, (bf16_t*)(ws + WS_WD), 0, i - 1408, t);
-    }
-}
-
-__device__ __forceinline__ void rows_phase(PR P, const int mode) {
-    const int tid = fresh_tid(); const int lane = tid & 63; const int gw = blockIdx.x * 8 + (tid >> 6), nw = gridDim.x * 8;
+        if (i < 704) tconv_tile(wg, 1024, DFF, (bf16_t*)(ws + WS_WGU), 1, i, t, wv);
+        else if (i < 1408) tconv_tile(wu, 1024, DFF, (bf16_t*)(ws + WS_WGU), 2, i - 704, t, wv);
+        else tconv_tile(wd, DFF, 1024, (bf16_t*)(ws + WS_WD), 0, i - 1408, t, wv);
+    }
+}
+
+__device__ __forceinline__ void rows_phase(PR P, const int mode, const int wv) {
+    const int tid = fresh_tid(wv); const int lane = tid & 63; const int gw = blockIdx.x * 8 + (tid >> 6), nw = gridDim.x * 8;
     const float* FO = (const float*)(P.ws + WS_FO); bf16_t* XN = (bf16_t*)(P.ws + WS_XN);
     const float* gpost = P.norm_g + (mode == 1 ? 1 : (mode == 2 ? 3 : 5)) * 1024;
     const float* gnext = P.norm_g + (mode == 0 ? 0 : (mode == 1 ? 2 : 4)) * 1024;
@@ -321,8 +381,8 @@
     }
 }
 
-__device__ __forceinline__ void p0_prologue(PR P, LAS float* ldsf) {
-    const int tid = fresh_tid(); const size_t gt = (size_t)blockIdx.x * 512 + tid, nth = (size_t)gridDim.x * 512;
+__device__ __forceinline__ void p0_prologue(PR P, LAS float* ldsf, const int wv) {
+    const int tid = fresh_tid(wv); const size_t gt = (size_t)blockIdx.x * 512 + tid, nth = (size_t)gridDim.x * 512;
     { float* rc = (float*)(P.ws + WS_ROPE); float* rs = rc + 2052 * 64;
       for (size_t i = gt; i < 2052 * 64; i += nth) { const int p = (int)(i >> 6), f = (int)(i & 63); const int pos = p < 2048 ? p : 16384 + (p - 2048);
           double inv = 1.0; for (int q = 0; q < f; ++q) inv *= 0.8659643233600653;
@@ -336,16 +396,16 @@
           Wl[i] = f2bf(v); } }
     { bf16_t* XN = (bf16_t*)(P.ws + WS_XN);
       for (size_t i = gt; i < 256 * 1024; i += nth) { const int r = (int)(i >> 10); XN[(size_t)MT * 1024 + i] = r < 128 ? f2bf(P.state_shift[i]) : (bf16_t)0; } }
-    ffn_weights(P.f1g, P.f1u, P.f1d, P.ws, ldsf);
+    ffn_weights(P.f1g, P.f1u, P.f1d, P.ws, ldsf, wv);
     for (int i = blockIdx.x; i < 1216; i += gridDim.x) {
-        if (i < 960) tconv_tile(P.w_in, 1024, NCOLS, (bf16_t*)(P.ws + WS_WIN), 0, i, ldsf);
-        else tconv_tile(P.w_out, 1024, 1024, (bf16_t*)(P.ws + WS_WOUT), 0, i - 960, ldsf);
-    }
-    rows_phase(P, 0);
-}
-
-__device__ __forceinline__ void lora_prep(PR P) {
-    const int tid = fresh_tid(); const int lane = tid & 63; const int gw = blockIdx.x * 8 + (tid >> 6), nw = gridDim.x * 8;
+        if (i < 960) tconv_tile(P.w_in, 1024, NCOLS, (bf16_t*)(P.ws + WS_WIN), 0, i, ldsf, wv);
+        else tconv_tile(P.w_out, 1024, 1024, (bf16_t*)(P.ws + WS_WOUT), 0, i - 960, ldsf, wv);
+    }
+    rows_phase(P, 0, wv);
+}
+
+__device__ __forceinline__ void lora_prep(PR P, const int wv) {
+    const int tid = fresh_tid(wv); const int lane = tid & 63; const int gw = blockIdx.x * 8 + (tid >> 6), nw = gridDim.x * 8;
     const bf16_t* PS = (const bf16_t*)(P.ws + WS_BIG); bf16_t* LA = (bf16_t*)(P.ws + WS_LA);
     const float4 mu = *(const float4*)(P.mu + 1536 + lane * 4); const int kind = lane >> 4;
     for (int row = gw; row < MT; row += nw) {
@@ -362,9 +422,9 @@
 }
 
 template <bool SAMPLE>
-__device__ __forceinline__ void rwkv_unit(PR P, LAS float* lds, const int b, const int h, const int half) {
+__device__ __forceinline__ void rwkv_unit(PR P, LAS float* lds, const int b, const int h, const int half, const int wv) {
     constexpr int T = SAMPLE ? 4 : 2048, TC = SAMPLE ? 4 : 32, NCH = T / TC;
-    const int tid = fresh_tid(), lane = tid & 63, wid = tid >> 6;
+    const int tid = fresh_tid(wv), lane = tid & 63, wid = tid >> 6;
     const bf16_t* PS = (const bf16_t*)(P.ws + WS_BIG); const bf16_t* OMD = (const bf16_t*)(P.ws + WS_OMD); const bf16_t* ASIG = (const bf16_t*)(P.ws + WS_ASIG);
     bf16_t* YS = (bf16_t*)(P.ws + WS_YS);
     const int row_base = SAMPLE ? MP + b * 4 : b * 2048;
@@ -420,8 +480,8 @@
 #undef RW_MIX
 }
 
-__device__ __forceinline__ void ret_sample_unit(PR P, LAS float* lds, const int b, const int h) {
-    const int tid = fresh_tid(), lane = tid & 63, wid = tid >> 6;
+__device__ __forceinline__ void ret_sample_unit(PR P, LAS float* lds, const int b, const int h, const int wv) {
+    const int tid = fresh_tid(wv), lane = tid & 63, wid = tid >> 6;
     const bf16_t* PS = (const bf16_t*)(P.ws + WS_BIG); bf16_t* Y = (bf16_t*)(P.ws + WS_XN);
     const float* rc = (const float*)(P.ws + WS_ROPE); const float* rs = rc + 2052 * 64;
     LAS float* q = lds; LAS float* k = lds + 512; LAS float* v = lds + 1024; LAS float* Pm = lds + 1536; LAS float* y2p = lds + 1600; LAS float* red = lds + 1600 + 2048;
@@ -460,11 +520,11 @@
     __syncthreads();
 }
 
-__device__ __forceinline__ void ret_prompt_unit(PR P, LAS unsigned char* lds, const int b, const int h) {
+__device__ __forceinline__ void ret_prompt_unit(PR P, LAS unsigned char* lds, const int b, const int h, const int wv) {
     constexpr int RS = 136, BUFE = 128 * RS;
     LAS bf16_t* QP = (LAS bf16_t*)lds; LAS bf16_t* KB = QP + BUFE; LAS bf16_t* VT = KB + BUFE; LAS bf16_t* ST = VT + BUFE;
     LAS float* YST = (LAS float*)lds;
-    const int tid = fresh_tid(), lane = tid & 63, wid = tid >> 6, wr = wid >> 1, wc = wid & 1, fr = lane & 15, fq = lane >> 4;
+    const int tid = fresh_tid(wv), lane = tid & 63, wid = tid >> 6, wr = wid >> 1, wc = wid & 1, fr = lane & 15, fq = lane >> 4;
     const bf16_t* PS = (const bf16_t*)(P.ws + WS_BIG); bf16_t* Y = (bf16_t*)(P.ws + WS_XN);
     const float* rc = (const float*)(P.ws + WS_ROPE); const float* rs = rc + 2052 * 64;
     const float lg2 = log2f(1.0f - exp2f(-5.0f - (float)h)); const float c_dec = exp2f(lg2 * 128.0f);
@@ -595,22 +655,42 @@
                 P.out[O_RTP + ((size_t)(b * 4 + h) * 128 + d) * 128 + e] = accS[mt][nt][j]; }
 }
 
-__device__ __forceinline__ void rwkv_post(PR P) {
-    const int tid = fresh_tid(); const int lane = tid & 63; const int gw = blockIdx.x * 8 + (tid >> 6), nw = gridDim.x * 8;
+__device__ __forceinline__ void rwkv_post(PR P, const int wv) {
+    const int tid = fresh_tid(wv); const int lane = tid & 63; const int gw = blockIdx.x * 8 + (tid >> 6), nw = gridDim.x * 8;
+    const int sub = lane >> 4, cg4 = (lane & 15) * 4;
     const bf16_t* PS = (const bf16_t*)(P.ws + WS_BIG); const bf16_t* ASIG = (const bf16_t*)(P.ws + WS_ASIG); const bf16_t* YS = (const bf16_t*)(P.ws + WS_YS);
     const bf16_t* G = (const bf16_t*)(P.ws + WS_WIN); bf16_t* Y = (bf16_t*)(P.ws + WS_XN);
-    for (int task = gw; task < MT * 8; task += nw) { const int row = task >> 3, h = task & 7, ch = h * 64 + lane;
-        const float ys = bf2f(YS[(size_t)row * 512 + ch]);
-        const float mean = wave_sum(ys) * (1.0f / 64.0f); const float dl = ys - mean; const float var = wave_sum(dl * dl) * (1.0f / 64.0f);
-        const float yn = dl * rsqrtf(var + 64e-5f) * P.lnx_w[ch] + P.lnx_b[ch];
+    for (int task = gw; task < MT * 2; task += nw) {
+        const int item = task * 4 + sub, row = item >> 3, h = item & 7, ch = h * 64 + cg4;
+        const u32x2 yr = *(const u32x2*)(YS + (size_t)row * 512 + ch);
         const bf16_t* cp = PS + (size_t)row * NCOLS + ch; const int pr = prev_row(row);
-        float r = bf2f(cp[0]), k = bf2f(cp[512]), v = bf2f(cp[1024]); float pr_r = 0.f, pr_k = 0.f, pr_v = 0.f;
-        if (pr >= 0) { const bf16_t* pp = PS + (size_t)pr * NCOLS + ch; pr_r = bf2f(pp[0]); pr_k = bf2f(pp[512]); pr_v = bf2f(pp[1024]); }
-        r += (pr_r - r) * P.mu[ch]; k += (pr_k - k) * P.mu[512 + ch]; v += (pr_v - v) * P.mu[1024 + ch];
-        const float a = bf2f(ASIG[(size_t)row * 512 + ch]); const float kn = k * (1.0f + (a - 1.0f) * P.k_a[ch]);
-        const float bonus = wave_sum(r * kn * P.r_k[ch]) * v;
-        const float g = bf2f(G[(size_t)row * 512 + ch]);
-        Y[(size_t)row * 1024 + ch] = f2bf((yn + bonus) * g);
+        const u32x2 c_r = *(const u32x2*)cp, c_k = *(const u32x2*)(cp + 512), c_v = *(const u32x2*)(cp + 1024);
+        u32x2 p_r = (u32x2){0u, 0u}, p_k = p_r, p_v = p_r;
+        if (pr >= 0) { const bf16_t* pp = PS + (size_t)pr * NCOLS + ch; p_r = *(const u32x2*)pp; p_k = *(const u32x2*)(pp + 512); p_v = *(const u32x2*)(pp + 1024); }
+        const u32x2 ar = *(const u32x2*)(ASIG + (size_t)row * 512 + ch), gr = *(const u32x2*)(G + (size_t)row * 512 + ch);
+        const float4 mr = *(const float4*)(P.mu + ch), mk = *(const float4*)(P.mu + 512 + ch), mv = *(const float4*)(P.mu + 1024 + ch);
+        const float4 ka = *(const float4*)(P.k_a + ch), rk = *(const float4*)(P.r_k + ch), lw = *(const float4*)(P.lnx_w + ch), lb = *(const float4*)(P.lnx_b + ch);
+        const float ys[4] = {lo_bf(yr.x), hi_bf(yr.x), lo_bf(yr.y), hi_bf(yr.y)};
+        const float mean = row16_sum(ys[0] + ys[1] + ys[2] + ys[3]) * (1.0f / 64.0f);
+        float dl[4], s2 = 0.f;
+#pragma unroll
+        for (int j = 0; j < 4; ++j) { dl[j] = ys[j] - mean; s2 += dl[j] * dl[j]; }
+        const float rstd = rsqrtf(row16_sum(s2) * (1.0f / 64.0f) + 64e-5f);
+        const float cr[4] = {lo_bf(c_r.x), hi_bf(c_r.x), lo_bf(c_r.y), hi_bf(c_r.y)}, ck[4] = {lo_bf(c_k.x), hi_bf(c_k.x), lo_bf(c_k.y), hi_bf(c_k.y)}, cv[4] = {lo_bf(c_v.x), hi_bf(c_v.x), lo_bf(c_v.y), hi_bf(c_v.y)};
+        const float qr[4] = {lo_bf(p_r.x), hi_bf(p_r.x), lo_bf(p_r.y), hi_bf(p_r.y)}, qk[4] = {lo_bf(p_k.x), hi_bf(p_k.x), lo_bf(p_k.y), hi_bf(p_k.y)}, qv[4] = {lo_bf(p_v.x), hi_bf(p_v.x), lo_bf(p_v.y), hi_bf(p_v.y)};
+        const float aa[4] = {lo_bf(ar.x), hi_bf(ar.x), lo_bf(ar.y), hi_bf(ar.y)}, gg[4] = {lo_bf(gr.x), hi_bf(gr.x), lo_bf(gr.y), hi_bf(gr.y)};
+        const float m_r[4] = {mr.x, mr.y, mr.z, mr.w}, m_k[4] = {mk.x, mk.y, mk.z, mk.w}, m_v[4] = {mv.x, mv.y, mv.z, mv.w};
+        const float kaa[4] = {ka.x, ka.y, ka.z, ka.w}, rkk[4] = {rk.x, rk.y, rk.z, rk.w}, lww[4] = {lw.x, lw.y, lw.z, lw.w}, lbb[4] = {lb.x, lb.y, lb.z, lb.w};
+        float v[4], bp = 0.f;
+#pragma unroll
+        for (int j = 0; j < 4; ++j) { const float r = cr[j] + (qr[j] - cr[j]) * m_r[j], k = ck[j] + (qk[j] - ck[j]) * m_k[j]; v[j] = cv[j] + (qv[j] - cv[j]) * m_v[j];
+            const float kn = k * (1.0f + (aa[j] - 1.0f) * kaa[j]); bp += r * kn * rkk[j]; }
+        const float bonus = row16_sum(bp);
+        float o[4];
+#pragma unroll
+        for (int j = 0; j < 4; ++j) o[j] = (dl[j] * rstd * lww[j] + lbb[j] + bonus * v[j]) * gg[j];
+        u32x2 w; w.x = pg8::cvt_pk_bf16(o[0], o[1]); w.y = pg8::cvt_pk_bf16(o[2], o[3]);
+        *(u32x2*)(Y + (size_t)row * 1024 + ch) = w;
     }
 }
 
@@ -619,56 +699,86 @@
     cg::grid_group grid = cg::this_grid();
     LAS unsigned char* lds = (LAS unsigned char*)shm; LAS float* ldsf = (LAS float*)shm;
     const int G = gridDim.x, bx = blockIdx.x;
+    const int wv = __builtin_amdgcn_readfirstlane(threadIdx.x >> 6);
     const CAS Params* kp = (const CAS Params*)__builtin_amdgcn_kernarg_segment_ptr();
 #define P (*kp)
 #define FRESH() asm volatile("" : "+s"(kp))
-    unsigned char* ws = P.ws;
-    bf16_t* XN = (bf16_t*)(ws + WS_XN); bf16_t* ACT = (bf16_t*)(ws + WS_BIG); float* FO = (float*)(ws + WS_FO); bf16_t* PS = (bf16_t*)(ws + WS_BIG);
+#ifndef REP_SYNC
+#define REP_SYNC 1
+#endif
+#ifndef REP_P7
+#define REP_P7 1
+#endif
+#ifndef REP_FFN1
+#define REP_FFN1 1
+#endif
+#ifndef REP_P8
+#define REP_P8 1
+#endif
+#define GSYNC() do { for (int r_ = 0; r_ < REP_SYNC; ++r_) xcd_barrier((unsigned*)ws, (volatile LAS unsigned*)(lds + LDS_BYTES - 16), wv); FRESH(); } while (0)
+#define ws (kp->ws)
+#define XN ((bf16_t*)(ws + WS_XN))
+#define ACT ((bf16_t*)(ws + WS_BIG))
+#define FO ((float*)(ws + WS_FO))
+#define PS ((bf16_t*)(ws + WS_BIG))
     pg8::StaticOrder S;
+    { unsigned* barw = (unsigned*)ws; const int t0 = fresh_tid(wv); if (bx == 0) for (int i = t0; i < XCD_BAR_WORDS; i += 512) barw[i] = 0u;
+      if (t0 < 4) ((LAS unsigned*)(lds + LDS_BYTES - 16))[t0] = 0u; }
 #ifndef PHM
 #define PHM 0xFFFF
 #endif
 #define PH(k) if ((PHM >> (k)) & 1)
-    PH(0) p0_prologue(P, ldsf);
+    PH(0) p0_prologue(P, ldsf, wv);
     grid.sync(); FRESH();
-    PH(1) { pg8::Gemm g{XN, (const bf16_t*)(ws + WS_WGU), MT, NGU, 1024}; S.init(MT, NGU, G, bx); pg8::EpiSwiGLU E{ACT, DFF}; pg8::gemm_phase(lds, g, S, E); }
-    grid.sync(); FRESH();
-    PH(2) { pg8::Gemm g{ACT, (const bf16_t*)(ws + WS_WD), MT, 1024, DFF}; S.init(MT, 1024, G, bx); pg8::EpiF32 E{FO, 1024}; pg8::gemm_phase(lds, g, S, E); }
-    grid.sync(); FRESH();
-    PH(3) rows_phase(P, 1);
-    grid.sync(); FRESH();
-    PH(4) { pg8::Gemm g{XN, (const bf16_t*)(ws + WS_WIN), MIN_, NCOLS, 1024}; S.init(MIN_, NCOLS, G, bx); pg8::EpiBf16 E{PS, NCOLS}; pg8::gemm_phase(lds, g, S, E); }
-    grid.sync(); FRESH();
-    PH(5) lora_prep(P);
-    grid.sync(); FRESH();
+    if (fresh_tid(wv) == 0) (void)xb_add(&((unsigned*)ws)[XB_XCNT(xb_xcc_id())], 1u);
+    for (int rep1 = 0; rep1 < REP_FFN1; ++rep1) {
+    PH(1) { pg8::Gemm g{XN, (const bf16_t*)(ws + WS_WGU), MT, NGU, 1024}; S.init(MT, NGU, G, bx); pg8::EpiSwiGLU E{ACT, DFF}; pg8::gemm_phase(lds, g, S, E, wv); }
+    GSYNC();
+    PH(2) { pg8::Gemm g{ACT, (const bf16_t*)(ws + WS_WD), MT, 1024, DFF}; S.init(MT, 1024, G, bx); pg8::EpiF32 E{FO, 1024}; pg8::gemm_phase(lds, g, S, E, wv); }
+    GSYNC();
+    }
+    PH(3) rows_phase(P, 1, wv);
+    GSYNC();
+    PH(4) { pg8::Gemm g{XN, (const bf16_t*)(ws + WS_WIN), MIN_, NCOLS, 1024}; S.init(MIN_, NCOLS, G, bx); pg8::EpiBf16 E{PS, NCOLS}; pg8::gemm_phase(lds, g, S, E, wv); }
+    GSYNC();
+    PH(5) lora_prep(P, wv);
+    GSYNC();
     PH(6) { pg8::Gemm g{(const bf16_t*)(ws + WS_LA), (const bf16_t*)(ws + WS_WL), MT, 1536, 256}; S.init(MT, 1536, G, bx);
-      pg8::EpiLora E{(bf16_t*)(ws + WS_OMD), (bf16_t*)(ws + WS_ASIG), (bf16_t*)(ws + WS_WIN), P.w0, P.a0}; pg8::gemm_phase(lds, g, S, E); }
-    grid.sync(); FRESH();
+      pg8::EpiLora E{(bf16_t*)(ws + WS_OMD), (bf16_t*)(ws + WS_ASIG), (bf16_t*)(ws + WS_WIN), P.w0, P.a0}; pg8::gemm_phase(lds, g, S, E, wv); }
+    GSYNC();
+    for (int rep7 = 0; rep7 < REP_P7; ++rep7) {
     PH(7) for (int u = bx; u < 160; u += G) {
 #ifndef NO_RWKVP
-        if (u < 128) rwkv_unit<false>(P, ldsf, u >> 4, (u >> 1) & 7, u & 1);
+        if (u < 128) rwkv_unit<false>(P, ldsf, u >> 4, (u >> 1) & 7, u & 1, wv);
 #endif
 #ifndef NO_RETP
-        if (u >= 128) ret_prompt_unit(P, lds, (u - 128) >> 2, (u - 128) & 3);
+        if (u >= 128) ret_prompt_unit(P, lds, (u - 128) >> 2, (u - 128) & 3, wv);
 #endif
     }
     PH(14) { const int sb0 = G > 192 ? 160 : 0;
-      for (int u = bx - sb0; u >= 0 && u < 2560; u += G - sb0) { if (u < 2048) rwkv_unit<true>(P, ldsf, u >> 4, (u >> 1) & 7, u & 1); else ret_sample_unit(P, ldsf, (u - 2048) >> 2, (u - 2048) & 3); } }
-    grid.sync(); FRESH();
-    PH(8) rwkv_post(P);
-    grid.sync(); FRESH();
-    PH(9) { pg8::Gemm g{XN, (const bf16_t*)(ws + WS_WOUT), MT, 1024, 1024}; S.init(MT, 1024, G, bx); pg8::EpiF32 E{FO, 1024}; pg8::gemm_phase(lds, g, S, E); }
-    grid.sync(); FRESH();
-    PH(10) { ffn_weights(P.f2g, P.f2u, P.f2d, ws, ldsf);
-    rows_phase(P, 2); }
-    grid.sync(); FRESH();
-    PH(11) { pg8::Gemm g{XN, (const bf16_t*)(ws + WS_WGU), MT, NGU, 1024}; S.init(MT, NGU, G, bx); pg8::EpiSwiGLU E{ACT, DFF}; pg8::gemm_phase(lds, g, S, E); }
-    grid.sync(); FRESH();
-    PH(12) { pg8::Gemm g{ACT, (const bf16_t*)(ws + WS_WD), MT, 1024, DFF}; S.init(MT, 1024, G, bx); pg8::EpiF32 E{FO, 1024}; pg8::gemm_phase(lds, g, S, E); }
-    grid.sync(); FRESH();
-    PH(13) rows_phase(P, 3);
-}
-
+      for (int u = bx - sb0; u >= 0 && u < 2560; u += G - sb0) { if (u < 2048) rwkv_unit<true>(P, ldsf, u >> 4, (u >> 1) & 7, u & 1, wv); else ret_sample_unit(P, ldsf, (u - 2048) >> 2, (u - 2048) & 3, wv); } }
+    }
+    GSYNC();
+    for (int rep8 = 0; rep8 < REP_P8; ++rep8) PH(8) rwkv_post(P, wv);
+    GSYNC();
+    PH(9) { pg8::Gemm g{XN, (const bf16_t*)(ws + WS_WOUT), MT, 1024, 1024}; S.init(MT, 1024, G, bx); pg8::EpiF32 E{FO, 1024}; pg8::gemm_phase(lds, g, S, E, wv); }
+    GSYNC();
+    PH(10) { ffn_weights(P.f2g, P.f2u, P.f2d, ws, ldsf, wv);
+    rows_phase(P, 2, wv); }
+    GSYNC();
+    PH(11) { pg8::Gemm g{XN, (const bf16_t*)(ws + WS_WGU), MT, NGU, 1024}; S.init(MT, NGU, G, bx); pg8::EpiSwiGLU E{ACT, DFF}; pg8::gemm_phase(lds, g, S, E, wv); }
+    GSYNC();
+    PH(12) { pg8::Gemm g{ACT, (const bf16_t*)(ws + WS_WD), MT, 1024, DFF}; S.init(MT, 1024, G, bx); pg8::EpiF32 E{FO, 1024}; pg8::gemm_phase(lds, g, S, E, wv); }
+    GSYNC();
+    PH(13) rows_phase(P, 3, wv);
+}
+
+#undef ws
+#undef XN
+#undef ACT
+#undef FO
+#undef PS
+#undef P
 extern "C" void kernel_launch(void* const* d_in, const int* in_sizes, int n_in, void* d_out, int out_size, void* d_ws, size_t ws_size, hipStream_t stream) {
     static int grid = 0;
     if (grid == 0) {
```

Result: faster. 1.531 ms (-18.8%).
